# Kernel optimization log

Hardware: AMD Instinct MI355X
Metric: run time of the kernel (lower is better)

Reference implementation:

```python
"""Hybrid bidirectional encoder trunk: DEPTH layers of a single pre-RMSNorm mixer sub-layer with three parallel token mixers
(bidirectional chunked gated DeltaNet, banded windowed GQA with sink logits, dense differential attention), each branch gated
by its own SiLU path, projected to D_MODEL, merged with per-channel sigmoid gates and passed through one output projection.
The same parameters serve two request groups:
  x_prompt (BATCH, SEQ, D_MODEL)        -> y_prompt (BATCH, SEQ, D_MODEL)
  x_sample (DEC_BATCH, DEC_SEQ, D_MODEL) -> y_sample (DEC_BATCH, DEC_SEQ, D_MODEL)
"""
import math
import jax, jax.numpy as jnp
from jax import lax

D_MODEL = 2048
BATCH = 2
SEQ = 16384
DEPTH = 4
DEC_BATCH = 8
DEC_SEQ = 4096

GDN_HEADS = 8
GDN_DK = 128
GDN_DV = 128
GDN_CONV = 3
GDN_CHUNK = 64
GDN_WIDTH = GDN_HEADS * GDN_DV
GDN_CONV_CH = 2 * GDN_HEADS * GDN_DK + GDN_HEADS * GDN_DV
SWA_HEADS = 8
SWA_KV_HEADS = 2
SWA_DH = 128
SWA_WINDOW = 128
SWA_BLOCK = 128
SWA_WIDTH = SWA_HEADS * SWA_DH
DIFF_HEADS = 8
DIFF_DH = 64
DIFF_DV = 2 * DIFF_DH
DIFF_WIDTH = DIFF_HEADS * DIFF_DV
DIFF_QBLOCK = 128
N_BRANCH = 3
BRANCH_WIDTH = GDN_WIDTH
NORM_EPS = 1e-6

IN_SIZES = (
    GDN_CONV_CH,
    GDN_WIDTH,
    2 * GDN_HEADS,
    2 * GDN_HEADS,
    SWA_HEADS * SWA_DH,
    2 * SWA_KV_HEADS * SWA_DH,
    SWA_WIDTH,
    2 * DIFF_HEADS * DIFF_DH,
    2 * DIFF_HEADS * DIFF_DH,
    DIFF_WIDTH,
    DIFF_WIDTH,
    N_BRANCH * D_MODEL,
)
IN_WIDTH = sum(IN_SIZES)


def rms_norm(x, gain):
    xf = x.astype(jnp.float32)
    y = xf * lax.rsqrt(jnp.mean(xf * xf, axis=-1, keepdims=True) + NORM_EPS)
    return (y * gain.astype(jnp.float32)).astype(x.dtype)


def l2_normalize(x):
    return x * lax.rsqrt(jnp.sum(x * x, axis=-1, keepdims=True) + NORM_EPS)


def alibi_slopes(n_heads):
    return jnp.asarray([2.0 ** (-8.0 * (h + 1) / n_heads) for h in range(n_heads)], jnp.float32)


def split_columns(a, sizes):
    idx, acc = [], 0
    for s in sizes[:-1]:
        acc += s
        idx.append(acc)
    return jnp.split(a, idx, axis=-1)


def centred_depthwise_conv(x, w):
    k = w.shape[0]
    pad = k // 2
    t = x.shape[1]
    xp = jnp.pad(x, ((0, 0), (pad, pad), (0, 0)))
    return sum(xp[:, j:j + t] * w[j] for j in range(k))


def gated_delta_chunked(q, k, v, g, beta):
    """One direction of the gated delta rule S_t = a_t (I - b_t k_t k_t^T) S_{t-1} + b_t k_t v_t^T, o_t = S_t^T q_t.
    q,k (B,T,H,DK) float32 (normalised, q scaled); v (B,T,H,DV); g (B,T,H) log decay; beta (B,T,H)."""
    b, t, h, dk = q.shape
    dv = v.shape[-1]
    c = GDN_CHUNK
    n = t // c

    def chunks(a):
        return jnp.moveaxis(a.reshape((b, n, c, h) + a.shape[3:]), 3, 1)

    q, k, v, g, beta = chunks(q), chunks(k), chunks(v), chunks(g), chunks(beta)
    gc = jnp.cumsum(g, axis=-1)
    idx = jnp.arange(c)
    incl = idx[:, None] >= idx[None, :]
    strict = idx[:, None] > idx[None, :]
    decay = jnp.exp(jnp.where(incl, gc[..., :, None] - gc[..., None, :], -jnp.inf))
    kb = k * beta[..., None]
    low = jnp.einsum('bhncd,bhnsd->bhncs', kb, k) * decay * strict
    m = low + jnp.eye(c, dtype=jnp.float32)
    rhs = jnp.concatenate([v * beta[..., None], kb * jnp.exp(gc)[..., None]], axis=-1)
    sol = lax.linalg.triangular_solve(m, rhs, left_side=True, lower=True, unit_diagonal=True)
    u, w = sol[..., :dv], sol[..., dv:]
    qk = jnp.einsum('bhncd,bhnsd->bhncs', q, k) * decay
    q_dec = q * jnp.exp(gc)[..., None]
    g_last = gc[..., -1]
    k_dec = k * jnp.exp(g_last[..., None] - gc)[..., None]

    def step(s, xs):
        q_n, w_n, u_n, qk_n, k_n, gl_n = xs
        v_new = u_n - jnp.einsum('bhcd,bhde->bhce', w_n, s)
        o = jnp.einsum('bhcd,bhde->bhce', q_n, s) + jnp.einsum('bhcs,bhse->bhce', qk_n, v_new)
        s = s * jnp.exp(gl_n)[..., None, None] + jnp.einsum('bhcd,bhce->bhde', k_n, v_new)
        return s, o

    xs = tuple(jnp.moveaxis(a, 2, 0) for a in (q_dec, w, u, qk, k_dec, g_last))
    s0 = jnp.zeros((b, h, dk, dv), jnp.float32)
    _, o = lax.scan(step, s0, xs)
    o = jnp.moveaxis(o, 0, 2)
    return jnp.moveaxis(o, 1, 3).reshape(b, t, h, dv)


def gdn_mixer(qkv, z, beta_raw, a_raw, conv_w, a_log, dt_bias, norm_gain):
    b, t, _ = qkv.shape
    f32 = jnp.float32
    qkv = jax.nn.silu(centred_depthwise_conv(qkv, conv_w)).astype(f32)
    q, k, v = jnp.split(qkv, [GDN_HEADS * GDN_DK, 2 * GDN_HEADS * GDN_DK], axis=-1)
    q = l2_normalize(q.reshape(b, t, GDN_HEADS, GDN_DK)) * (GDN_DK ** -0.5)
    k = l2_normalize(k.reshape(b, t, GDN_HEADS, GDN_DK))
    v = v.reshape(b, t, GDN_HEADS, GDN_DV)
    beta = jax.nn.sigmoid(beta_raw.astype(f32)).reshape(b, t, 2, GDN_HEADS)
    g = -jnp.exp(a_log.astype(f32)) * jax.nn.softplus(a_raw.astype(f32).reshape(b, t, 2, GDN_HEADS) + dt_bias.astype(f32))
    o_fwd = gated_delta_chunked(q, k, v, g[:, :, 0], beta[:, :, 0])
    flip = lambda a: jnp.flip(a, axis=1)
    o_bwd = flip(gated_delta_chunked(flip(q), flip(k), flip(v), flip(g[:, :, 1]), flip(beta[:, :, 1])))
    o = rms_norm(o_fwd + o_bwd, norm_gain).astype(z.dtype)
    return o.reshape(b, t, GDN_WIDTH) * jax.nn.silu(z)


def swa_mixer(q, kv, z, q_gain, k_gain, sink):
    b, t, _ = q.shape
    h, kvh, dh, blk = SWA_HEADS, SWA_KV_HEADS, SWA_DH, SWA_BLOCK
    grp = h // kvh
    nb = t // blk
    q = rms_norm(q.reshape(b, t, h, dh), q_gain)
    k, v = jnp.split(kv, 2, axis=-1)
    k = rms_norm(k.reshape(b, t, kvh, dh), k_gain)
    v = v.reshape(b, t, kvh, dh)

    def neighbourhood(a):
        ap = jnp.pad(a, ((0, 0), (blk, blk), (0, 0), (0, 0)))
        parts = [ap[:, j * blk:j * blk + t].reshape(b, nb, blk, kvh, dh) for j in range(3)]
        return jnp.concatenate(parts, axis=2)

    kb, vb = neighbourhood(k), neighbourhood(v)
    qb = q.reshape(b, nb, blk, kvh, grp, dh)
    s = jnp.einsum('bnqkgd,bnskd->bnkgqs', qb, kb).astype(jnp.float32) * (dh ** -0.5)
    qi = jnp.arange(blk)
    si = jnp.arange(3 * blk)
    rel = si[None, :] - blk - qi[:, None]
    k_pos = jnp.arange(nb)[:, None] * blk - blk + si[None, :]
    valid = (jnp.abs(rel) <= SWA_WINDOW)[None] & ((k_pos >= 0) & (k_pos < t))[:, None, :]
    slopes = alibi_slopes(h).reshape(kvh, grp)
    s = s - slopes[:, :, None, None] * jnp.abs(rel).astype(jnp.float32)
    s = jnp.where(valid[:, None, None], s, -jnp.inf)
    sink_l = sink.astype(jnp.float32).reshape(kvh, grp)[:, :, None, None]
    mx = jnp.maximum(jnp.max(s, axis=-1, keepdims=True), sink_l)
    p = jnp.exp(s - mx)
    p = p / (jnp.sum(p, axis=-1, keepdims=True) + jnp.exp(sink_l - mx))
    o = jnp.einsum('bnkgqs,bnskd->bnqkgd', p.astype(v.dtype), vb)
    return o.reshape(b, t, SWA_WIDTH) * jax.nn.silu(z)


def diff_mixer(q, k, v, z, q_gain, k_gain, lam, norm_gain, lambda_init):
    b, t, _ = q.shape
    h, d, qbk = DIFF_HEADS, DIFF_DH, DIFF_QBLOCK
    nq = t // qbk
    q = rms_norm(q.reshape(b, t, h, 2, d), q_gain)
    k = rms_norm(k.reshape(b, t, h, 2, d), k_gain)
    v = v.reshape(b, t, h, DIFF_DV)
    lf = lam.astype(jnp.float32)
    lmbda = jnp.exp(jnp.sum(lf[0] * lf[1])) - jnp.exp(jnp.sum(lf[2] * lf[3])) + lambda_init
    slopes = alibi_slopes(h)
    k_pos = jnp.arange(t)
    qb = jnp.moveaxis(q.reshape(b, nq, qbk, h, 2, d), 1, 0)

    def block(args):
        q_blk, start = args
        s = jnp.einsum('bqhmd,bshmd->bhmqs', q_blk, k).astype(jnp.float32) * (d ** -0.5)
        q_pos = start + jnp.arange(qbk)
        dist = jnp.abs(q_pos[:, None] - k_pos[None, :]).astype(jnp.float32)
        s = s - slopes[:, None, None, None] * dist
        p = jax.nn.softmax(s, axis=-1)
        a = p[:, :, 0] - lmbda * p[:, :, 1]
        return jnp.einsum('bhqs,bshe->bqhe', a.astype(v.dtype), v)

    o = lax.map(block, (qb, jnp.arange(nq) * qbk))
    o = jnp.moveaxis(o, 0, 1).reshape(b, t, h, DIFF_DV)
    o = rms_norm(o, norm_gain) * (1.0 - lambda_init)
    return o.reshape(b, t, DIFF_WIDTH) * jax.nn.silu(z)


def encoder_layer(x, layer_idx, norm_gain, w_in, conv_w, gdn_a_log, gdn_dt_bias, gdn_norm_gain,
                  swa_q_gain, swa_k_gain, swa_sink, diff_q_gain, diff_k_gain, diff_lambda,
                  diff_norm_gain, w_branch, w_out):
    b, t, _ = x.shape
    hn = rms_norm(x, norm_gain)
    proj = hn @ w_in
    (g_qkv, g_z, g_beta, g_a, s_q, s_kv, s_z, d_q, d_k, d_v, d_z, merge) = split_columns(proj, IN_SIZES)
    y_a = gdn_mixer(g_qkv, g_z, g_beta, g_a, conv_w, gdn_a_log, gdn_dt_bias, gdn_norm_gain)
    y_b = swa_mixer(s_q, s_kv, s_z, swa_q_gain, swa_k_gain, swa_sink)
    lambda_init = 0.8 - 0.6 * math.exp(-0.3 * layer_idx)
    y_c = diff_mixer(d_q, d_k, d_v, d_z, diff_q_gain, diff_k_gain, diff_lambda, diff_norm_gain, lambda_init)
    branches = jnp.stack([y_a, y_b, y_c], axis=2)
    widened = jnp.einsum('btnc,ncd->btnd', branches, w_branch)
    gates = jax.nn.sigmoid(merge.reshape(b, t, N_BRANCH, D_MODEL))
    merged = jnp.sum(gates * widened, axis=2)
    return x + merged @ w_out


def run_trunk(x, norm_gain, w_in, conv_w, gdn_a_log, gdn_dt_bias, gdn_norm_gain, swa_q_gain,
              swa_k_gain, swa_sink, diff_q_gain, diff_k_gain, diff_lambda, diff_norm_gain, w_branch, w_out):
    for l in range(DEPTH):
        x = encoder_layer(x, l, norm_gain[l], w_in[l], conv_w[l], gdn_a_log[l], gdn_dt_bias[l],
                          gdn_norm_gain[l], swa_q_gain[l], swa_k_gain[l], swa_sink[l], diff_q_gain[l],
                          diff_k_gain[l], diff_lambda[l], diff_norm_gain[l], w_branch[l], w_out[l])
    return x


def setup_inputs(seed: int = 0) -> dict:
    key = jax.random.key(seed)
    ks = jax.random.split(key, 20)
    f32 = jnp.float32
    nrm = lambda k, shape: jax.random.normal(k, shape, f32)
    x_prompt = nrm(ks[0], (BATCH, SEQ, D_MODEL))
    x_sample = nrm(ks[1], (DEC_BATCH, DEC_SEQ, D_MODEL))
    norm_gain = 1.0 + 0.02 * nrm(ks[2], (DEPTH, D_MODEL))
    w_in = nrm(ks[3], (DEPTH, D_MODEL, IN_WIDTH)) * (D_MODEL ** -0.5)
    conv_w = nrm(ks[4], (DEPTH, GDN_CONV, GDN_CONV_CH)) * (GDN_CONV ** -0.5)
    gdn_a_log = jnp.log(jax.random.uniform(ks[5], (DEPTH, 2, GDN_HEADS), f32, 1.0, 16.0))
    dt = jnp.exp(jax.random.uniform(ks[6], (DEPTH, 2, GDN_HEADS), f32, math.log(1e-3), math.log(1e-1)))
    gdn_dt_bias = dt + jnp.log(-jnp.expm1(-dt))
    gdn_norm_gain = 1.0 + 0.02 * nrm(ks[7], (DEPTH, GDN_DV))
    swa_q_gain = 1.0 + 0.02 * nrm(ks[8], (DEPTH, SWA_DH))
    swa_k_gain = 1.0 + 0.02 * nrm(ks[9], (DEPTH, SWA_DH))
    swa_sink = 0.5 * nrm(ks[10], (DEPTH, SWA_HEADS))
    diff_q_gain = 1.0 + 0.02 * nrm(ks[11], (DEPTH, DIFF_DH))
    diff_k_gain = 1.0 + 0.02 * nrm(ks[12], (DEPTH, DIFF_DH))
    diff_lambda = 0.1 * nrm(ks[13], (DEPTH, 4, DIFF_DH))
    diff_norm_gain = 1.0 + 0.02 * nrm(ks[14], (DEPTH, DIFF_DV))
    w_branch = nrm(ks[15], (DEPTH, N_BRANCH, BRANCH_WIDTH, D_MODEL)) * (BRANCH_WIDTH ** -0.5)
    w_out = nrm(ks[16], (DEPTH, D_MODEL, D_MODEL)) * ((2.0 * DEPTH * D_MODEL) ** -0.5)
    return {"x_prompt": x_prompt, "x_sample": x_sample, "norm_gain": norm_gain, "w_in": w_in,
            "conv_w": conv_w, "gdn_a_log": gdn_a_log, "gdn_dt_bias": gdn_dt_bias,
            "gdn_norm_gain": gdn_norm_gain, "swa_q_gain": swa_q_gain, "swa_k_gain": swa_k_gain,
            "swa_sink": swa_sink, "diff_q_gain": diff_q_gain, "diff_k_gain": diff_k_gain,
            "diff_lambda": diff_lambda, "diff_norm_gain": diff_norm_gain, "w_branch": w_branch,
            "w_out": w_out}


def reference(x_prompt, x_sample, norm_gain, w_in, conv_w, gdn_a_log, gdn_dt_bias, gdn_norm_gain,
              swa_q_gain, swa_k_gain, swa_sink, diff_q_gain, diff_k_gain, diff_lambda, diff_norm_gain,
              w_branch, w_out):
    y_prompt = run_trunk(x_prompt, norm_gain, w_in, conv_w, gdn_a_log, gdn_dt_bias, gdn_norm_gain,
                         swa_q_gain, swa_k_gain, swa_sink, diff_q_gain, diff_k_gain, diff_lambda,
                         diff_norm_gain, w_branch, w_out)
    y_sample = run_trunk(x_sample, norm_gain, w_in, conv_w, gdn_a_log, gdn_dt_bias, gdn_norm_gain,
                         swa_q_gain, swa_k_gain, swa_sink, diff_q_gain, diff_k_gain, diff_lambda,
                         diff_norm_gain, w_branch, w_out)
    return (y_prompt, y_sample)
```

## Files before the change

kernel.hip:

```cpp
#include <hip/hip_runtime.h>
#include <cstdio>
#include <cstdint>
namespace pg8 {
#define PG8_LAS __attribute__((address_space(3)))
typedef unsigned short bf16_t;
typedef short bf16x8 __attribute__((ext_vector_type(8)));
typedef float f32x4 __attribute__((ext_vector_type(4)));
typedef unsigned u32x4 __attribute__((ext_vector_type(4)));
constexpr int BM = 256, BK = 64, HALF = 128, HTB = HALF * BK * 2  , STAGE_BYTES = 8 * HTB, NXCD = 8, WGM = 8;

__host__ __device__ __forceinline__ int lds_byte(int r, int c) { const int st = (r >> 4) * 2 + (c >> 5), rr = r & 15, cc = c & 31, ob = rr * 64 + cc * 2; return st * 1024 + (ob ^ (((ob >> 9) & 1) << 5)); }
__host__ __device__ __forceinline__ void stage_rc(int b, int& R, int& C) { const int st = b / 1024, sb = b % 1024, swz = sb ^ (((sb >> 9) & 1) << 5); R = (st >> 1) * 16 + swz / 64; C = (st & 1) * 32 + (swz % 64) / 2; }
__host__ __device__ __forceinline__ int perm32(int rho) { const int n = rho >> 4, i = rho & 15; return 8 * (i >> 2) + 4 * n + (i & 3); }

struct Unit { int pm, pn; };
struct Gemm { const bf16_t* A; const bf16_t* Bt; int M, N, K; };

struct StaticOrder {
    int nM, nN, nwg, G, c;
    __host__ __device__ void init(int M, int N, int G_, int c_) { nM = M / BM; nN = N / BM; nwg = nM * nN; G = G_; c = c_; }
    __host__ __device__ bool next(int i, Unit& u) const {
        const long L = (long)i * G + c; if (L >= nwg) return false;
        int wgid = (int)L; { const int q = nwg / NXCD, r = nwg % NXCD, xcd = wgid % NXCD, off = wgid / NXCD; wgid = (xcd < r ? xcd * (q + 1) : r * (q + 1) + (xcd - r) * q) + off; }
        const int nig = WGM * nN, gid = wgid / nig, fm = gid * WGM, gsz = (nM - fm) < WGM ? (nM - fm) : WGM;
        u.pm = fm + ((wgid % nig) % gsz); u.pn = (wgid % nig) / gsz; return true;
    }
    __device__ __forceinline__ void a_ready(const Unit&) const {}
    __device__ __forceinline__ void done(const Unit&) const {}
};

__device__ __forceinline__ unsigned cvt_pk_bf16(float lo, float hi) { unsigned r; asm volatile("v_cvt_pk_bf16_f32 %0, %1, %2" : "=v"(r) : "v"(lo), "v"(hi)); return r; }
__device__ __forceinline__ float sigmoid_f(float v) { return __builtin_amdgcn_rcpf(1.0f + __builtin_amdgcn_exp2f(-1.4426950408889634f * v)); }
__device__ __forceinline__ float bflo(unsigned w) { return __uint_as_float(w << 16); }
__device__ __forceinline__ float bfhi(unsigned w) { return __uint_as_float(w & 0xffff0000u); }

struct EpiProj {
    static constexpr bool PERM = true, AFTER_DRAIN = false;
    bf16_t* O; int ldc; int sig_lo, sig_hi;
    __device__ __forceinline__ void operator()(const f32x4 (&acc)[2][2][4][2], const Unit& u, int wr, int wc, int fr, int fq) const {
        const int row0 = u.pm * BM + wr * 64 + fr, col0 = u.pn * BM + wc * 32 + 8 * fq;
        const bool sig = (u.pn >= sig_lo) && (u.pn < sig_hi);
#pragma unroll
        for (int ai = 0; ai < 2; ++ai)
#pragma unroll
            for (int m = 0; m < 4; ++m) { bf16_t* rowp = O + (size_t)(row0 + ai * HALF + m * 16) * ldc + col0;
#pragma unroll
                for (int bj = 0; bj < 2; ++bj) { f32x4 v0 = acc[ai][bj][m][0], v1 = acc[ai][bj][m][1];
                    if (sig) {
#pragma unroll
                        for (int j = 0; j < 4; ++j) { v0[j] = sigmoid_f(v0[j]); v1[j] = sigmoid_f(v1[j]); } }
                    u32x4 w; w.x = cvt_pk_bf16(v0[0], v0[1]); w.y = cvt_pk_bf16(v0[2], v0[3]); w.z = cvt_pk_bf16(v1[0], v1[1]); w.w = cvt_pk_bf16(v1[2], v1[3]);
                    *(u32x4*)(rowp + bj * HALF) = w; } }
    }
};
template <int STEP> struct EpiMerge {
    static constexpr bool PERM = true, AFTER_DRAIN = false;
    const bf16_t* G; int ldg; float* T; int ldt; bf16_t* O; int ldo;
    __device__ __forceinline__ void operator()(const f32x4 (&acc)[2][2][4][2], const Unit& u, int wr, int wc, int fr, int fq) const {
        const int row0 = u.pm * BM + wr * 64 + fr, col0 = u.pn * BM + wc * 32 + 8 * fq;
#pragma unroll
        for (int ai = 0; ai < 2; ++ai)
#pragma unroll
            for (int m = 0; m < 4; ++m) { const size_t row = (size_t)(row0 + ai * HALF + m * 16);
#pragma unroll
                for (int bj = 0; bj < 2; ++bj) { const int col = col0 + bj * HALF;
                    const u32x4 gw = *(const u32x4*)(G + row * ldg + col);
                    f32x4 v0 = acc[ai][bj][m][0], v1 = acc[ai][bj][m][1];
                    v0[0] *= bflo(gw.x); v0[1] *= bfhi(gw.x); v0[2] *= bflo(gw.y); v0[3] *= bfhi(gw.y);
                    v1[0] *= bflo(gw.z); v1[1] *= bfhi(gw.z); v1[2] *= bflo(gw.w); v1[3] *= bfhi(gw.w);
                    float* tp = T + row * ldt + col;
                    if (STEP >= 1) { v0 = v0 + *(const f32x4*)tp; v1 = v1 + *(const f32x4*)(tp + 4); }
                    if (STEP <= 1) { *(f32x4*)tp = v0; *(f32x4*)(tp + 4) = v1; }
                    else { u32x4 w; w.x = cvt_pk_bf16(v0[0], v0[1]); w.y = cvt_pk_bf16(v0[2], v0[3]); w.z = cvt_pk_bf16(v1[0], v1[1]); w.w = cvt_pk_bf16(v1[2], v1[3]);
                        *(u32x4*)(O + row * ldo + col) = w; }
                    asm volatile("" ::: "memory"); } }
    }
};
struct EpiOut {
    static constexpr bool PERM = false, AFTER_DRAIN = false;
    const float* base; float* out; int ldc;
    __device__ __forceinline__ void operator()(const f32x4 (&acc)[2][2][4][2], const Unit& u, int wr, int wc, int fr, int fq) const {
        const int row0 = u.pm * BM + wr * 64 + fr, col0 = u.pn * BM + wc * 32 + 4 * fq;
#pragma unroll
        for (int ai = 0; ai < 2; ++ai)
#pragma unroll
            for (int m = 0; m < 4; ++m) { const size_t off = (size_t)(row0 + ai * HALF + m * 16) * ldc + col0;
#pragma unroll
                for (int bj = 0; bj < 2; ++bj)
#pragma unroll
                    for (int n = 0; n < 2; ++n) { const f32x4 b = *(const f32x4*)(base + off + bj * HALF + n * 16); *(f32x4*)(out + off + bj * HALF + n * 16) = b + acc[ai][bj][m][n]; } }
    }
};

template <class Epi, class Sched, bool ALIGN_EPI = false, bool SP2 = false>
__device__ __forceinline__ void gemm_phase(PG8_LAS unsigned char* lds, const Gemm g, const Sched& S, const Epi& E) {
    int tid_ = threadIdx.x; asm volatile("" : "+v"(tid_));
    const int tid = tid_, wid = __builtin_amdgcn_readfirstlane(tid >> 6), lane = tid & 63, wr = wid >> 2, wc = wid & 3, fr = lane & 15, fq = lane >> 4;
    const int K = g.K, nt = K / BK;
    unsigned voffA[2], voffB[2];
#pragma unroll
    for (int i = 0; i < 2; ++i) { int R, C; stage_rc(tid * 16 + i * 8192, R, C); const int Rb = Epi::PERM ? ((R & ~31) + perm32(R & 31)) : R;
        voffA[i] = (unsigned)(R * K + C) * 2u; voffB[i] = (unsigned)(Rb * K + C) * 2u; }
    const size_t kstep = (size_t)(BK * 2);
    const size_t hstep = (size_t)HALF * K * 2;
    const size_t tstep = 2 * hstep;
    const unsigned ldsw = (unsigned)wid * 1024u;
    const int aoff = lds_byte(wr * 64 + fr, fq * 8), boff = lds_byte(wc * 32 + fr, fq * 8);
#define PG8_SA(b, h) (((b) * 2 + (h)) * HTB)
#define PG8_SB(b, h) ((4 + (b) * 2 + (h)) * HTB)
#define PG8_STAGE(bufoff, gbase, voff) do { _Pragma("unroll") for (int _i = 0; _i < 2; ++_i) \
        __builtin_amdgcn_global_load_lds((const unsigned*)((const char*)(gbase) + (voff)[_i]), (PG8_LAS unsigned*)(lds + (bufoff) + ldsw + _i * 8192), 16, 0, 0); } while (0)
#define PG8_LDA(dst, b, h) do { _Pragma("unroll") for (int m = 0; m < 4; ++m) _Pragma("unroll") for (int k = 0; k < 2; ++k) dst[m][k] = *(const PG8_LAS bf16x8*)(lds + PG8_SA(b, h) + aoff + m * 2048 + k * 1024); } while (0)
#define PG8_LDB(dst, b, h) do { _Pragma("unroll") for (int n = 0; n < 2; ++n) _Pragma("unroll") for (int k = 0; k < 2; ++k) dst[n][k] = *(const PG8_LAS bf16x8*)(lds + PG8_SB(b, h) + boff + n * 2048 + k * 1024); } while (0)
#define PG8_MMA(ai, bj, At, Bt) do { __builtin_amdgcn_s_setprio(1); _Pragma("unroll") for (int m = 0; m < 4; ++m) _Pragma("unroll") for (int n = 0; n < 2; ++n) _Pragma("unroll") for (int k = 0; k < 2; ++k) \
        acc[ai][bj][m][n] = __builtin_amdgcn_mfma_f32_16x16x32_bf16(Bt[n][k], At[m][k], acc[ai][bj][m][n], 0, 0, 0); __builtin_amdgcn_s_setprio(0); } while (0)
#define PG8_WAIT_V(n) asm volatile("s_waitcnt vmcnt(" #n ")" ::: "memory")
#define PG8_WAIT_L(n) asm volatile("s_waitcnt lgkmcnt(" #n ")" ::: "memory")
#define PG8_BAR __builtin_amdgcn_s_barrier()
#define PG8_SCHED __builtin_amdgcn_sched_barrier(0)
    Unit cur, nxt; int ui = 0;
    if (!S.next(0, cur)) return;
    f32x4 acc[2][2][4][2];
#pragma unroll
    for (int a = 0; a < 2; ++a)
#pragma unroll
        for (int b = 0; b < 2; ++b)
#pragma unroll
            for (int m = 0; m < 4; ++m)
#pragma unroll
                for (int n = 0; n < 2; ++n) acc[a][b][m][n] = (f32x4){0.f, 0.f, 0.f, 0.f};
    bf16x8 At[4][2], B0[2][2], B1[2][2];
    const char* cA = (const char*)g.A + (size_t)cur.pm * tstep; const char* cB = (const char*)g.Bt + (size_t)cur.pn * tstep;
    S.a_ready(cur);
    if constexpr (SP2) {
        PG8_STAGE(PG8_SB(0, 0), cB, voffB); PG8_STAGE(PG8_SB(0, 1), cB + hstep, voffB); PG8_STAGE(PG8_SA(0, 0), cA, voffA); PG8_STAGE(PG8_SA(0, 1), cA + hstep, voffA);
        if (wr == 1) PG8_BAR;
        PG8_WAIT_V(2); PG8_BAR;
        PG8_STAGE(PG8_SB(1, 0), cB + kstep, voffB); PG8_STAGE(PG8_SA(1, 0), cA + kstep, voffA); PG8_STAGE(PG8_SB(1, 1), cB + hstep + kstep, voffB);
        PG8_WAIT_V(6); PG8_BAR;
    } else {
        PG8_STAGE(PG8_SB(0, 0), cB, voffB); PG8_STAGE(PG8_SA(0, 0), cA, voffA); PG8_STAGE(PG8_SB(0, 1), cB + hstep, voffB); PG8_STAGE(PG8_SA(0, 1), cA + hstep, voffA);
        if (wr == 1) PG8_BAR;
        PG8_WAIT_V(4); PG8_BAR;
        PG8_STAGE(PG8_SB(1, 0), cB + kstep, voffB); PG8_STAGE(PG8_SA(1, 0), cA + kstep, voffA); PG8_STAGE(PG8_SB(1, 1), cB + hstep + kstep, voffB);
        PG8_WAIT_V(6); PG8_BAR;
    }
    for (;;) {
        const bool has_next = S.next(ui + 1, nxt);
        const char* nA = has_next ? (const char*)g.A + (size_t)nxt.pm * tstep : cA; const char* nB = has_next ? (const char*)g.Bt + (size_t)nxt.pn * tstep : cB;
        for (int t = 0; t < nt; t += 2) {
            const bool last = (t == nt - 2);
            const char* a1 = cA + (size_t)(t + 1) * kstep;
            const char* a2 = last ? nA : cA + (size_t)(t + 2) * kstep; const char* b2 = last ? nB : cB + (size_t)(t + 2) * kstep;
            const char* a3 = a2 + kstep; const char* b3 = b2 + kstep;
            if (last && has_next) S.a_ready(nxt);
            if constexpr (SP2) {
            PG8_LDB(B0, 0, 0); PG8_LDB(B1, 0, 1); PG8_SCHED; PG8_LDA(At, 0, 0); PG8_STAGE(PG8_SA(1, 1), a1 + hstep, voffA);
            PG8_WAIT_V(8); PG8_WAIT_L(0); PG8_BAR; PG8_MMA(0, 0, At, B0); PG8_MMA(0, 1, At, B1); PG8_BAR; PG8_SCHED;
            PG8_LDA(At, 0, 1); PG8_STAGE(PG8_SB(0, 0), b2, voffB); PG8_STAGE(PG8_SB(0, 1), b2 + hstep, voffB); PG8_STAGE(PG8_SA(0, 0), a2, voffA);
            PG8_WAIT_V(8); PG8_WAIT_L(0); PG8_BAR; PG8_MMA(1, 0, At, B0); PG8_MMA(1, 1, At, B1); PG8_BAR; PG8_SCHED;
            PG8_LDB(B0, 1, 0); PG8_LDB(B1, 1, 1); PG8_SCHED; PG8_LDA(At, 1, 0); PG8_STAGE(PG8_SA(0, 1), a2 + hstep, voffA);
            PG8_WAIT_V(8); PG8_WAIT_L(0); PG8_BAR; PG8_MMA(0, 0, At, B0); PG8_MMA(0, 1, At, B1); PG8_BAR; PG8_SCHED;
            PG8_LDA(At, 1, 1); PG8_STAGE(PG8_SB(1, 0), b3, voffB); PG8_STAGE(PG8_SB(1, 1), b3 + hstep, voffB); PG8_STAGE(PG8_SA(1, 0), a3, voffA);
            PG8_WAIT_V(8); PG8_WAIT_L(0); PG8_BAR; PG8_MMA(1, 0, At, B0); PG8_MMA(1, 1, At, B1); PG8_BAR; PG8_SCHED;
            } else {
            PG8_LDB(B0, 0, 0); PG8_SCHED; PG8_LDA(At, 0, 0); PG8_STAGE(PG8_SA(1, 1), a1 + hstep, voffA);
            PG8_WAIT_L(8); PG8_BAR; PG8_WAIT_L(0); PG8_MMA(0, 0, At, B0); PG8_BAR; PG8_SCHED;
            PG8_LDB(B1, 0, 1); PG8_STAGE(PG8_SB(0, 0), b2, voffB);
            PG8_BAR; PG8_WAIT_L(0); PG8_MMA(0, 1, At, B1); PG8_BAR;
            PG8_LDA(At, 0, 1); PG8_STAGE(PG8_SA(0, 0), a2, voffA);
            PG8_BAR; PG8_WAIT_L(0); PG8_MMA(1, 0, At, B0); PG8_BAR; PG8_SCHED;
            PG8_STAGE(PG8_SB(0, 1), b2 + hstep, voffB);
            PG8_WAIT_V(6); PG8_BAR; PG8_MMA(1, 1, At, B1); PG8_BAR;
            PG8_LDB(B0, 1, 0); PG8_SCHED; PG8_LDA(At, 1, 0); PG8_STAGE(PG8_SA(0, 1), a2 + hstep, voffA);
            PG8_WAIT_L(8); PG8_BAR; PG8_WAIT_L(0); PG8_MMA(0, 0, At, B0); PG8_BAR; PG8_SCHED;
            PG8_LDB(B1, 1, 1); PG8_STAGE(PG8_SB(1, 0), b3, voffB);
            PG8_BAR; PG8_WAIT_L(0); PG8_MMA(0, 1, At, B1); PG8_BAR;
            PG8_LDA(At, 1, 1); PG8_STAGE(PG8_SA(1, 0), a3, voffA);
            PG8_BAR; PG8_WAIT_L(0); PG8_MMA(1, 0, At, B0); PG8_BAR; PG8_SCHED;
            PG8_STAGE(PG8_SB(1, 1), b3 + hstep, voffB);
            PG8_WAIT_V(6); PG8_BAR; PG8_MMA(1, 1, At, B1); PG8_BAR;
            }
        }
        if constexpr (ALIGN_EPI) { if (wr == 0) PG8_BAR; }
        if constexpr (!Epi::AFTER_DRAIN) { E(acc, cur, wr, wc, fr, fq); S.done(cur); }
        if (!has_next) break;
#pragma unroll
        for (int a = 0; a < 2; ++a)
#pragma unroll
            for (int b = 0; b < 2; ++b)
#pragma unroll
                for (int m = 0; m < 4; ++m)
#pragma unroll
                    for (int n = 0; n < 2; ++n) acc[a][b][m][n] = (f32x4){0.f, 0.f, 0.f, 0.f};
        cur = nxt; cA = nA; cB = nB; ++ui;
        if constexpr (ALIGN_EPI) { if (wr == 1) PG8_BAR; }
    }
    PG8_WAIT_V(0);
    if constexpr (!ALIGN_EPI) { if (wr == 0) PG8_BAR; }
    PG8_BAR;
    if constexpr (Epi::AFTER_DRAIN) { E.fused(acc, cur, wr, wc, fr, fq, lds, wid, lane); S.done(cur); }
#undef PG8_SA
#undef PG8_SB
#undef PG8_STAGE
#undef PG8_LDA
#undef PG8_LDB
#undef PG8_MMA
#undef PG8_WAIT_V
#undef PG8_WAIT_L
#undef PG8_BAR
#undef PG8_SCHED
}
}

#define GAS __attribute__((address_space(1)))
#define LAS __attribute__((address_space(3)))
typedef unsigned short bf16;
typedef unsigned v4u __attribute__((ext_vector_type(4)));
typedef unsigned v2u __attribute__((ext_vector_type(2)));
typedef float f32x4 __attribute__((ext_vector_type(4)));
typedef float f32x16 __attribute__((ext_vector_type(16)));
typedef short bf16x8 __attribute__((ext_vector_type(8)));
typedef short s16x4 __attribute__((ext_vector_type(4)));

constexpr int DM = 2048, DEPTH = 4, NTOK = 65536, PASS_ROWS = 16384, NPASS = 4;
constexpr int IN_REAL = 16928, NPROJ = 17152, LDP = NPROJ;
constexpr int C_GQKV = 0, C_GZ = 3072, C_SQ = 4096, C_SKV = 5120, C_SZ = 5632, C_DQ = 6656, C_DK = 7680, C_DV = 8704, C_DZ = 9728, C_GATE = 10752, C_BA = 16896;
constexpr float NORM_EPS = 1e-6f, LOG2E = 1.4426950408889634f;
constexpr int NWAVES = 8, NTHREADS = 512;

constexpr size_t MiB = 1u << 20;
constexpr size_t WS_CTL = 0, CTL_ZERO_BYTES = 1 * MiB;
constexpr size_t WS_WIN = 1 * MiB;
constexpr size_t SZ_WIN_L = (size_t)NPROJ * DM * 2;
constexpr size_t WS_WBR = WS_WIN + 4 * SZ_WIN_L;
constexpr size_t SZ_WBR_1 = (size_t)2048 * 1024 * 2;
constexpr size_t WS_WOUT = WS_WBR + 12 * SZ_WBR_1;
constexpr size_t SZ_WOUT_L = (size_t)DM * DM * 2;
constexpr size_t WS_HN = WS_WOUT + 4 * SZ_WOUT_L;
constexpr size_t WS_PROJ = WS_HN + (size_t)PASS_ROWS * DM * 2;
constexpr size_t WS_Y = WS_PROJ + (size_t)PASS_ROWS * NPROJ * 2;
constexpr size_t SZ_Y1 = (size_t)PASS_ROWS * 1024 * 2;
constexpr size_t WS_GDN = WS_Y + 3 * SZ_Y1;
constexpr int REC_BYTES = 73728, REC_FW = 0, REC_FQ = 16384, REC_FK = 32768, REC_FQK = 49152, REC_FU = 57344, REC_LOAD = 57344;
constexpr size_t WS_GAM = WS_GDN + (size_t)2 * 256 * 8 * REC_BYTES;
constexpr size_t WS_ODIR = WS_GAM + 16384;
constexpr size_t WS_MTMP = WS_ODIR + 2 * SZ_Y1;
constexpr size_t WS_MRG = WS_MTMP + (size_t)PASS_ROWS * DM * 4;
constexpr size_t WS_PARK = WS_MRG + (size_t)PASS_ROWS * DM * 2;
constexpr size_t WS_END = WS_PARK + (size_t)256 * 8 * 64 * 64 * 4;
constexpr int CW_BAR = 4096;
constexpr int CW_QUEUE = 16384;

constexpr int LDS_BYTES = 147456;
constexpr int MISC_OFF = LDS_BYTES - 256;

#define LDS_WAIT() asm volatile("s_waitcnt lgkmcnt(0)" ::: "memory")
#define VM_WAIT() asm volatile("s_waitcnt vmcnt(0)" ::: "memory")
__device__ __forceinline__ float bf2f(bf16 b) { return __uint_as_float(((unsigned)b) << 16); }
__device__ __forceinline__ float bflo(unsigned w) { return __uint_as_float(w << 16); }
__device__ __forceinline__ float bfhi(unsigned w) { return __uint_as_float(w & 0xffff0000u); }
__device__ __forceinline__ unsigned cvtpk(float lo, float hi) { unsigned r; asm volatile("v_cvt_pk_bf16_f32 %0, %1, %2" : "=v"(r) : "v"(lo), "v"(hi)); return r; }
__device__ __forceinline__ bf16 f2bf1(float f) { return (bf16)(cvtpk(f, 0.f) & 0xffffu); }
__device__ __forceinline__ float wave_sum(float v) {
#pragma unroll
    for (int o = 1; o < 64; o <<= 1) v += __shfl_xor(v, o);
    return v;
}
__device__ __forceinline__ float silu_f(float v) { return v / (1.0f + __expf(-v)); }
__device__ __forceinline__ int crow(int r, int hi) { return (r & 3) + 8 * (r >> 2) + 4 * hi; }
#define MFMA32(a, b, c) __builtin_amdgcn_mfma_f32_32x32x16_bf16((a), (b), (c), 0, 0, 0)
#define XB_TMO      128
#define XB_XCNT(j)  (256  + 64 * (j))
#define XB_XSUB(j)  (1280 + 64 * (j))
#define XB_XGEN(j)  (2304 + 64 * (j))
#define XB_TOP      3328
#define XB_TOPGEN   3392
#define XCD_BAR_WORDS 3456
#define XB_SPIN_CAP (1u << 18)

__device__ __forceinline__ unsigned xb_ld(unsigned* p)              { return __hip_atomic_load(p, __ATOMIC_RELAXED, __HIP_MEMORY_SCOPE_AGENT); }
__device__ __forceinline__ unsigned xb_add(unsigned* p, unsigned v) { return __hip_atomic_fetch_add(p, v, __ATOMIC_RELAXED, __HIP_MEMORY_SCOPE_AGENT); }
__device__ __forceinline__ unsigned xb_xcc_id() { return (unsigned)__builtin_amdgcn_s_getreg((3 << 11) | 20) & 0xFu; }
#define XB_SPIN(cond, bar) do { unsigned _sp = 0; while (cond) { __builtin_amdgcn_s_sleep(1); \
    if ((++_sp & 255u) == 0u) { if (xb_ld(&(bar)[XB_TMO])) break; if (_sp > XB_SPIN_CAP) { atomicAdd(&(bar)[XB_TMO], 1u); break; } } } } while (0)

struct XcdBarrier {
    unsigned* bar; unsigned x;
    volatile LAS unsigned* st;
};

__device__ __forceinline__ XcdBarrier xcd_barrier_post(unsigned* bar, volatile LAS unsigned* st) {
    XcdBarrier b; b.bar = bar; b.x = xb_xcc_id(); b.st = st;
    if (threadIdx.x == 0) (void)xb_add(&bar[XB_XCNT(b.x)], 1u);
    return b;
}
__device__ __forceinline__ void xcd_barrier_complete(unsigned* bar, unsigned x, unsigned& nloc, unsigned& nx) {
    const unsigned G = gridDim.x * gridDim.y * gridDim.z;
    unsigned sum, cnt, mine, sp = 0u;
    for (;;) {
        sum = 0u; cnt = 0u; mine = 0u;
#pragma unroll
        for (unsigned j = 0; j < 16; ++j) { const unsigned c = xb_ld(&bar[XB_XCNT(j)]); sum += c; cnt += (c > 0u) ? 1u : 0u; mine = (j == x) ? c : mine; }
        if (sum == G) break;
        __builtin_amdgcn_s_sleep(1);
        if ((++sp & 255u) == 0u) { if (xb_ld(&bar[XB_TMO])) break; if (sp > XB_SPIN_CAP) { atomicAdd(&bar[XB_TMO], 1u); break; } }
    }
    nloc = mine > 0u ? mine : 1u; nx = cnt > 0u ? cnt : 1u;
}

__device__ __forceinline__ void xcd_barrier(const XcdBarrier& b) {
    asm volatile("s_waitcnt vmcnt(0)" ::: "memory");
    __syncthreads();
    if (threadIdx.x == 0) {
        unsigned* bar = b.bar;
        __builtin_amdgcn_s_waitcnt(0);
        unsigned nloc = b.st[0], nx = b.st[1];
        if (nloc == 0u) { xcd_barrier_complete(bar, b.x, nloc, nx); b.st[0] = nloc; b.st[1] = nx; }
        const unsigned old = xb_add(&bar[XB_XSUB(b.x)], 1u);
        const unsigned gen = old / nloc;
        if (old + 1u == (gen + 1u) * nloc) {
            __builtin_amdgcn_fence(__ATOMIC_RELEASE, "agent");
            asm volatile("s_waitcnt vmcnt(0)" ::: "memory");
            const unsigned og = xb_add(&bar[XB_TOP], 1u);
            const unsigned tg = og / nx;
            if (og + 1u == (tg + 1u) * nx) xb_add(&bar[XB_TOPGEN], 1u);
            else XB_SPIN(xb_ld(&bar[XB_TOPGEN]) == tg, bar);
            __builtin_amdgcn_fence(__ATOMIC_ACQUIRE, "agent");
            xb_add(&bar[XB_XGEN(b.x)], 1u);
            asm volatile("s_waitcnt vmcnt(0)" ::: "memory");
        } else {
            XB_SPIN(xb_ld(&bar[XB_XGEN(b.x)]) == gen, bar);
            __builtin_amdgcn_fence(__ATOMIC_ACQUIRE, "agent");
            asm volatile("s_waitcnt vmcnt(0)" ::: "memory");
        }
    }
    __syncthreads();
}
__device__ __forceinline__ void transpose_item(const float* W, int K, int N, bf16* WT, int k0, int n0, int drow0, LAS float* scr, int lane) {
#pragma unroll 8
    for (int i = 0; i < 32; ++i) { const int kk = 2 * i + (lane >> 5); scr[kk * 33 + (lane & 31)] = W[(size_t)(k0 + kk) * N + n0 + (lane & 31)]; }
    LDS_WAIT(); asm volatile("" ::: "memory");
    const int c = lane & 7;
#pragma unroll
    for (int j = 0; j < 4; ++j) { const int n = (lane >> 3) + 8 * j; const LAS float* s = scr + (8 * c) * 33 + n;
        v4u o; o.x = cvtpk(s[0 * 33], s[1 * 33]); o.y = cvtpk(s[2 * 33], s[3 * 33]); o.z = cvtpk(s[4 * 33], s[5 * 33]); o.w = cvtpk(s[6 * 33], s[7 * 33]);
        *(v4u*)(WT + (size_t)(drow0 + n) * K + k0 + 8 * c) = o; }
    LDS_WAIT(); asm volatile("" ::: "memory");
}
__device__ __forceinline__ void phase_prologue(LAS unsigned char* lds, const float* w_in, const float* w_branch, const float* w_out, unsigned char* ws, int gw, int ngw, int wave, int lane) {
    LAS float* scr = (LAS float*)(lds + wave * 16384);
    constexpr int NB_IN = IN_REAL / 32;
    constexpr int I_IN = 32 * NB_IN;
    constexpr int I_BR = 16 * 64;
    constexpr int I_OUT = 32 * 64;
    constexpr int TOT = 4 * I_IN + 12 * I_BR + 4 * I_OUT;
    for (int it = gw; it < TOT; it += ngw) {
        int r = it;
        if (r < 4 * I_IN) { const int l = r / I_IN; r -= l * I_IN; const int kb = r / NB_IN, nb = r % NB_IN, n0 = nb * 32;
            const int drow = (n0 < 4096) ? n0 : ((n0 < 4128) ? (C_BA + (n0 - 4096)) : (n0 - 32));
            transpose_item(w_in + (size_t)l * DM * IN_REAL, DM, IN_REAL, (bf16*)(ws + WS_WIN + (size_t)l * SZ_WIN_L), kb * 64, n0, drow, scr, lane); continue; }
        r -= 4 * I_IN;
        if (r < 12 * I_BR) { const int m = r / I_BR; r -= m * I_BR; const int kb = r / 64, nb = r % 64;
            transpose_item(w_branch + (size_t)m * 1024 * 2048, 1024, 2048, (bf16*)(ws + WS_WBR + (size_t)m * SZ_WBR_1), kb * 64, nb * 32, nb * 32, scr, lane); continue; }
        r -= 12 * I_BR;
        { const int l = r / I_OUT; r -= l * I_OUT; const int kb = r / 64, nb = r % 64;
            transpose_item(w_out + (size_t)l * DM * DM, DM, DM, (bf16*)(ws + WS_WOUT + (size_t)l * SZ_WOUT_L), kb * 64, nb * 32, nb * 32, scr, lane); }
    }
    const v4u z = {0u, 0u, 0u, 0u};
    for (int i = gw * 64 + lane; i < 4 * 57344; i += ngw * 64) { const int l = i / 57344, q = i % 57344;
        *(v4u*)(ws + WS_WIN + (size_t)l * SZ_WIN_L + (size_t)IN_REAL * DM * 2 + (size_t)q * 16) = z; }
}
__device__ __forceinline__ void rms_row(const float* xrow, const float* gain, bf16* orow, int lane) {
    const f32x4* xr = (const f32x4*)xrow + lane; const f32x4* gr = (const f32x4*)gain + lane;
    f32x4 v[8]; float s = 0.f;
#pragma unroll
    for (int j = 0; j < 8; ++j) { v[j] = xr[64 * j]; s += (v[j].x * v[j].x + v[j].y * v[j].y) + (v[j].z * v[j].z + v[j].w * v[j].w); }
    const float rstd = 1.0f / sqrtf(wave_sum(s) * (1.0f / DM) + NORM_EPS);
    v2u* o8 = (v2u*)orow + lane;
#pragma unroll
    for (int j = 0; j < 8; ++j) { const f32x4 g = gr[64 * j]; v2u o; o.x = cvtpk(v[j].x * rstd * g.x, v[j].y * rstd * g.y); o.y = cvtpk(v[j].z * rstd * g.z, v[j].w * rstd * g.w); o8[64 * j] = o; }
}
__device__ __forceinline__ void knorm_row(bf16* prow, const float* swa_k_gain, const float* diff_k_gain, int lane) {
    {
        v2u* p = (v2u*)(prow + C_SKV) + lane; const v2u w = *p;
        float a = bflo(w.x), b = bfhi(w.x), c = bflo(w.y), d = bfhi(w.y);
        float ss = (a * a + b * b) + (c * c + d * d);
#pragma unroll
        for (int o = 1; o < 32; o <<= 1) ss += __shfl_xor(ss, o);
        const float rs = 1.0f / sqrtf(ss * (1.0f / 128.0f) + NORM_EPS);
        const f32x4 g = *((const f32x4*)swa_k_gain + (lane & 31));
        v2u o; o.x = cvtpk(a * rs * g.x, b * rs * g.y); o.y = cvtpk(c * rs * g.z, d * rs * g.w); *p = o;
    }
    {
        v4u* p = (v4u*)(prow + C_DK) + 2 * lane; const v4u w0 = p[0], w1 = p[1];
        float x[16] = {bflo(w0.x), bfhi(w0.x), bflo(w0.y), bfhi(w0.y), bflo(w0.z), bfhi(w0.z), bflo(w0.w), bfhi(w0.w),
                       bflo(w1.x), bfhi(w1.x), bflo(w1.y), bfhi(w1.y), bflo(w1.z), bfhi(w1.z), bflo(w1.w), bfhi(w1.w)};
        float ss = 0.f;
#pragma unroll
        for (int e = 0; e < 16; ++e) ss += x[e] * x[e];
        ss += __shfl_xor(ss, 1); ss += __shfl_xor(ss, 2);
        const float rs = 1.0f / sqrtf(ss * (1.0f / 64.0f) + NORM_EPS);
        const float* g = diff_k_gain + 16 * (lane & 3);
#pragma unroll
        for (int e = 0; e < 16; ++e) x[e] *= rs * g[e];
        v4u o0, o1; o0.x = cvtpk(x[0], x[1]); o0.y = cvtpk(x[2], x[3]); o0.z = cvtpk(x[4], x[5]); o0.w = cvtpk(x[6], x[7]);
        o1.x = cvtpk(x[8], x[9]); o1.y = cvtpk(x[10], x[11]); o1.z = cvtpk(x[12], x[13]); o1.w = cvtpk(x[14], x[15]);
        p[0] = o0; p[1] = o1;
    }
}
__device__ __forceinline__ void gdn_final_row(const bf16* of, const bf16* ob, const bf16* zrow, const float* gain, bf16* yrow, int lane) {
    const v4u* pf = (const v4u*)of + 2 * lane; const v4u* pb = (const v4u*)ob + 2 * lane; const v4u* pz = (const v4u*)zrow + 2 * lane;
    float x[16], z[16];
#pragma unroll
    for (int q = 0; q < 2; ++q) { const v4u a = pf[q], b = pb[q], c = pz[q];
        x[8 * q + 0] = bflo(a.x) + bflo(b.x); x[8 * q + 1] = bfhi(a.x) + bfhi(b.x); x[8 * q + 2] = bflo(a.y) + bflo(b.y); x[8 * q + 3] = bfhi(a.y) + bfhi(b.y);
        x[8 * q + 4] = bflo(a.z) + bflo(b.z); x[8 * q + 5] = bfhi(a.z) + bfhi(b.z); x[8 * q + 6] = bflo(a.w) + bflo(b.w); x[8 * q + 7] = bfhi(a.w) + bfhi(b.w);
        z[8 * q + 0] = bflo(c.x); z[8 * q + 1] = bfhi(c.x); z[8 * q + 2] = bflo(c.y); z[8 * q + 3] = bfhi(c.y);
        z[8 * q + 4] = bflo(c.z); z[8 * q + 5] = bfhi(c.z); z[8 * q + 6] = bflo(c.w); z[8 * q + 7] = bfhi(c.w); }
    float ss = 0.f;
#pragma unroll
    for (int e = 0; e < 16; ++e) ss += x[e] * x[e];
    ss += __shfl_xor(ss, 1); ss += __shfl_xor(ss, 2); ss += __shfl_xor(ss, 4);
    const float rs = 1.0f / sqrtf(ss * (1.0f / 128.0f) + NORM_EPS);
    const float* g = gain + 16 * (lane & 7);
#pragma unroll
    for (int e = 0; e < 16; ++e) x[e] = x[e] * rs * g[e] * silu_f(z[e]);
    v4u o0, o1; o0.x = cvtpk(x[0], x[1]); o0.y = cvtpk(x[2], x[3]); o0.z = cvtpk(x[4], x[5]); o0.w = cvtpk(x[6], x[7]);
    o1.x = cvtpk(x[8], x[9]); o1.y = cvtpk(x[10], x[11]); o1.z = cvtpk(x[12], x[13]); o1.w = cvtpk(x[14], x[15]);
    v4u* py = (v4u*)yrow + 2 * lane; py[0] = o0; py[1] = o1;
}
constexpr int D1_QROW = 0, D1_KROW = 17408, D1_KT = 34816, D1_VT = 53248, D1_LM = 71680, D1_TB = 106496, D1_BETA = 143360, D1_GC = 143872, D1_END = 144384;
constexpr int ROWP = 272, TRP = 144, LMP = 272, TBP = 144;
__device__ __forceinline__ unsigned char* gdn_rec(unsigned char* ws, int d, int ci, int h) { return ws + WS_GDN + (((size_t)d * 256 + ci) * 8 + h) * REC_BYTES; }

__device__ __forceinline__ void gdn_prep_unit(LAS unsigned char* lds, unsigned char* ws, const float* conv_w, const float* a_log, const float* dt_bias,
                                              int l, int Tp, int ci, int h, int tid, int wave, int lane) {
    const bf16* PROJ = (const bf16*)(ws + WS_PROJ);
    const int row0 = ci * 64, tin = row0 % Tp; const bool first = (tin == 0), last = (tin + 64 == Tp);
    LAS float* BETA = (LAS float*)(lds + D1_BETA); LAS float* GC = (LAS float*)(lds + D1_GC);
    if (tid < 128) {
        const int d = tid >> 6, r = tid & 63, c = d ? 63 - r : r;
        const bf16* pr = PROJ + (size_t)(row0 + c) * LDP + C_BA;
        const float braw = bf2f(pr[d * 8 + h]), araw = bf2f(pr[16 + d * 8 + h]);
        const float beta = 1.0f / (1.0f + expf(-braw));
        const float x = araw + dt_bias[(l * 2 + d) * 8 + h];
        const float sp = fmaxf(x, 0.f) + log1pf(expf(-fabsf(x)));
        float gcv = -expf(a_log[(l * 2 + d) * 8 + h]) * sp;
#pragma unroll
        for (int off = 1; off < 64; off <<= 1) { const float t = __shfl_up(gcv, off); if (r >= off) gcv += t; }
        BETA[d * 64 + r] = beta; GC[d * 64 + r] = gcv;
        if (r == 63) ((float*)(ws + WS_GAM))[(d * 256 + ci) * 8 + h] = expf(gcv);
    }
    __syncthreads();
    {
        const int sub = tid & 15, ch0 = sub * 8;
#pragma unroll 1
        for (int rnd = 0; rnd < 6; ++rnd) {
            const int it = rnd * 32 + (tid >> 4), mat = it >> 6, c = it & 63;
            const int chan = mat * 1024 + h * 128 + ch0;
            const bf16* px = PROJ + (size_t)(row0 + c) * LDP + C_GQKV + chan;
            const v4u zz = {0u, 0u, 0u, 0u};
            const v4u x1 = *(const v4u*)px;
            const v4u x0 = (c == 0 && first) ? zz : *(const v4u*)(px - LDP);
            const v4u x2 = (c == 63 && last) ? zz : *(const v4u*)(px + LDP);
            const float* cw = conv_w + (size_t)l * 3 * 3072 + chan;
            const f32x4 w0a = *(const f32x4*)cw, w0b = *(const f32x4*)(cw + 4), w1a = *(const f32x4*)(cw + 3072), w1b = *(const f32x4*)(cw + 3072 + 4), w2a = *(const f32x4*)(cw + 6144), w2b = *(const f32x4*)(cw + 6144 + 4);
            const float w0[8] = {w0a.x, w0a.y, w0a.z, w0a.w, w0b.x, w0b.y, w0b.z, w0b.w}, w1[8] = {w1a.x, w1a.y, w1a.z, w1a.w, w1b.x, w1b.y, w1b.z, w1b.w}, w2[8] = {w2a.x, w2a.y, w2a.z, w2a.w, w2b.x, w2b.y, w2b.z, w2b.w};
            const float a0[8] = {bflo(x0.x), bfhi(x0.x), bflo(x0.y), bfhi(x0.y), bflo(x0.z), bfhi(x0.z), bflo(x0.w), bfhi(x0.w)};
            const float a1[8] = {bflo(x1.x), bfhi(x1.x), bflo(x1.y), bfhi(x1.y), bflo(x1.z), bfhi(x1.z), bflo(x1.w), bfhi(x1.w)};
            const float a2[8] = {bflo(x2.x), bfhi(x2.x), bflo(x2.y), bfhi(x2.y), bflo(x2.z), bfhi(x2.z), bflo(x2.w), bfhi(x2.w)};
            float y[8]; float ss = 0.f;
#pragma unroll
            for (int e = 0; e < 8; ++e) { const float a = a0[e] * w0[e] + a1[e] * w1[e] + a2[e] * w2[e]; y[e] = a / (1.0f + expf(-a)); ss += y[e] * y[e]; }
            if (mat < 2) {
                ss += __shfl_xor(ss, 1); ss += __shfl_xor(ss, 2); ss += __shfl_xor(ss, 4); ss += __shfl_xor(ss, 8);
                float rs = 1.0f / sqrtf(ss + NORM_EPS); if (mat == 0) rs *= 0.08838834764831845f;
#pragma unroll
                for (int e = 0; e < 8; ++e) y[e] *= rs;
            }
            if (mat == 0) {
                v4u o; o.x = cvtpk(y[0], y[1]); o.y = cvtpk(y[2], y[3]); o.z = cvtpk(y[4], y[5]); o.w = cvtpk(y[6], y[7]);
                *(LAS v4u*)(lds + D1_QROW + c * ROWP + ch0 * 2) = o;
                const int t = ch0 >> 5, kk = ch0 & 31, s = kk >> 4, b = (kk >> 3) & 1;
#pragma unroll
                for (int d = 0; d < 2; ++d) { const int r = d ? 63 - c : c; const float e = expf(GC[d * 64 + r]); const int i = r >> 5, rr = r & 31;
                    unsigned char* fb = gdn_rec(ws, d, ci, h) + REC_FQ + (((i * 4 + t) * 2 + s) * 64) * 16 + b * 8;
                    v2u lo, hi2; lo.x = cvtpk(y[0] * e, y[1] * e); lo.y = cvtpk(y[2] * e, y[3] * e); hi2.x = cvtpk(y[4] * e, y[5] * e); hi2.y = cvtpk(y[6] * e, y[7] * e);
                    *(v2u*)(fb + rr * 16) = lo; *(v2u*)(fb + (rr + 32) * 16) = hi2; }
            } else if (mat == 1) {
                v4u o; o.x = cvtpk(y[0], y[1]); o.y = cvtpk(y[2], y[3]); o.z = cvtpk(y[4], y[5]); o.w = cvtpk(y[6], y[7]);
                *(LAS v4u*)(lds + D1_KROW + c * ROWP + ch0 * 2) = o;
#pragma unroll
                for (int e = 0; e < 8; ++e) *(LAS bf16*)(lds + D1_KT + (ch0 + e) * TRP + c * 2) = f2bf1(y[e]);
            } else {
#pragma unroll
                for (int e = 0; e < 8; ++e) *(LAS bf16*)(lds + D1_VT + (ch0 + e) * TRP + c * 2) = f2bf1(y[e]);
            }
        }
    }
    __syncthreads();
    {
        const int r32 = lane & 31, hi = lane >> 5;
#pragma unroll 1
        for (int k = wave; k < 12; k += 8) {
            const int d = k / 6, sel = k % 6;
            int ta, tb; int boff;
            if (sel < 3) { ta = (sel >= 1); tb = (sel == 2); boff = D1_KROW; }
            else { ta = (sel == 5); tb = (sel >= 4); boff = D1_QROW; }
            const int ra = 32 * ta + r32, rb = 32 * tb + r32;
            const int rowa = d ? 63 - ra : ra, rowb = d ? 63 - rb : rb;
            const LAS unsigned char* pa = lds + D1_KROW + rowa * ROWP + hi * 16; const LAS unsigned char* pb = lds + boff + rowb * ROWP + hi * 16;
            f32x16 acc = {0.f, 0.f, 0.f, 0.f, 0.f, 0.f, 0.f, 0.f, 0.f, 0.f, 0.f, 0.f, 0.f, 0.f, 0.f, 0.f};
#pragma unroll
            for (int s = 0; s < 8; ++s) acc = MFMA32(*(const LAS bf16x8*)(pa + s * 32), *(const LAS bf16x8*)(pb + s * 32), acc);
            const int colp = 32 * tb + r32;
            const float gcc = GC[d * 64 + colp];
            if (sel < 3) {
                LAS float* Lm = (LAS float*)(lds + D1_LM + d * 17408);
#pragma unroll
                for (int r = 0; r < 16; ++r) { const int rp = 32 * ta + crow(r, hi);
                    const float v = (rp > colp) ? BETA[d * 64 + rp] * acc[r] * expf(GC[d * 64 + rp] - gcc) : 0.f;
                    Lm[rp * (LMP / 4) + colp] = v; }
            } else {
                float v[16];
#pragma unroll
                for (int r = 0; r < 16; ++r) { const int cp = 32 * ta + crow(r, hi);
                    v[r] = (colp >= cp) ? acc[r] * expf(gcc - GC[d * 64 + cp]) : 0.f; }
                unsigned char* fb = gdn_rec(ws, d, ci, h) + REC_FQK + (((tb * 2 + ta) * 2) * 64 + lane) * 16;
                v4u o0, o1; o0.x = cvtpk(v[0], v[1]); o0.y = cvtpk(v[2], v[3]); o0.z = cvtpk(v[4], v[5]); o0.w = cvtpk(v[6], v[7]);
                o1.x = cvtpk(v[8], v[9]); o1.y = cvtpk(v[10], v[11]); o1.z = cvtpk(v[12], v[13]); o1.w = cvtpk(v[14], v[15]);
                *(v4u*)fb = o0; *(v4u*)(fb + 1024) = o1;
            }
        }
    }
    __syncthreads();
    if (wave < 2) {
        const int d = wave, j = lane;
        const LAS float* Lm = (const LAS float*)(lds + D1_LM + d * 17408);
        const float bj = BETA[d * 64 + j], bgj = bj * expf(GC[d * 64 + j]);
        const int col = d ? 63 - j : j;
        LAS unsigned char* tb = lds + D1_TB + d * 18432 + col * 2;
        float t[64];
#pragma unroll
        for (int r = 0; r < 64; ++r) {
            float a4[4] = {(r == j) ? 1.f : 0.f, 0.f, 0.f, 0.f};
#pragma unroll
            for (int m4 = 0; m4 < (r + 3) / 4; ++m4) { const f32x4 lv = *(const LAS f32x4*)(Lm + r * (LMP / 4) + m4 * 4);
#pragma unroll
                for (int e = 0; e < 4; ++e) if (m4 * 4 + e < r) a4[e] -= lv[e] * t[m4 * 4 + e]; }
            const float a = (a4[0] + a4[1]) + (a4[2] + a4[3]);
            t[r] = a;
            *(LAS bf16*)(tb + r * TBP) = f2bf1(a * bj); *(LAS bf16*)(tb + 9216 + r * TBP) = f2bf1(a * bgj);
        }
    } else {
        const int rr = lane & 31, hh = lane >> 5;
#pragma unroll 1
        for (int f = wave - 2; f < 32; f += 6) {
            const int d = f >> 4, t = (f >> 2) & 3, ip = (f >> 1) & 1, s = f & 1;
            const int c0 = 32 * ip + 16 * s + 4 * hh;
            const float gl = GC[d * 64 + 63];
            const LAS unsigned char* kt = lds + D1_KT + (32 * t + rr) * TRP;
            float ea[4], eb[4];
#pragma unroll
            for (int x = 0; x < 4; ++x) { ea[x] = expf(gl - GC[d * 64 + c0 + x]); eb[x] = expf(gl - GC[d * 64 + c0 + 8 + x]); }
            float ka[4], kb[4];
            if (d == 0) { const v2u wa = *(const LAS v2u*)(kt + c0 * 2), wb = *(const LAS v2u*)(kt + (c0 + 8) * 2);
                ka[0] = bflo(wa.x); ka[1] = bfhi(wa.x); ka[2] = bflo(wa.y); ka[3] = bfhi(wa.y); kb[0] = bflo(wb.x); kb[1] = bfhi(wb.x); kb[2] = bflo(wb.y); kb[3] = bfhi(wb.y); }
            else { const v2u wa = *(const LAS v2u*)(kt + (60 - c0) * 2), wb = *(const LAS v2u*)(kt + (52 - c0) * 2);
                ka[3] = bflo(wa.x); ka[2] = bfhi(wa.x); ka[1] = bflo(wa.y); ka[0] = bfhi(wa.y); kb[3] = bflo(wb.x); kb[2] = bfhi(wb.x); kb[1] = bflo(wb.y); kb[0] = bfhi(wb.y); }
            v4u o; o.x = cvtpk(ka[0] * ea[0], ka[1] * ea[1]); o.y = cvtpk(ka[2] * ea[2], ka[3] * ea[3]); o.z = cvtpk(kb[0] * eb[0], kb[1] * eb[1]); o.w = cvtpk(kb[2] * eb[2], kb[3] * eb[3]);
            *(v4u*)(gdn_rec(ws, d, ci, h) + REC_FK + (((t * 2 + ip) * 2 + s) * 64 + lane) * 16) = o;
        }
    }
    __syncthreads();
    {
        const int r32 = lane & 31, hi = lane >> 5;
#pragma unroll 1
        for (int f = wave; f < 32; f += 8) {
            const int d = f >> 4, kind = (f >> 3) & 1, idx = f & 7;
            const LAS unsigned char* pa; const LAS unsigned char* pb;
            if (kind == 0) { const int i = idx >> 2, w = idx & 3;
                pa = lds + D1_TB + d * 18432 + (32 * i + r32) * TBP + hi * 16; pb = lds + D1_VT + (32 * w + r32) * TRP + hi * 16; }
            else { const int t = idx >> 1, i = idx & 1;
                pa = lds + D1_KT + (32 * t + r32) * TRP + hi * 16; pb = lds + D1_TB + d * 18432 + 9216 + (32 * i + r32) * TBP + hi * 16; }
            f32x16 acc = {0.f, 0.f, 0.f, 0.f, 0.f, 0.f, 0.f, 0.f, 0.f, 0.f, 0.f, 0.f, 0.f, 0.f, 0.f, 0.f};
#pragma unroll
            for (int s = 0; s < 4; ++s) acc = MFMA32(*(const LAS bf16x8*)(pa + s * 32), *(const LAS bf16x8*)(pb + s * 32), acc);
            const float sg = kind ? -1.f : 1.f;
            v4u o0, o1; o0.x = cvtpk(sg * acc[0], sg * acc[1]); o0.y = cvtpk(sg * acc[2], sg * acc[3]); o0.z = cvtpk(sg * acc[4], sg * acc[5]); o0.w = cvtpk(sg * acc[6], sg * acc[7]);
            o1.x = cvtpk(sg * acc[8], sg * acc[9]); o1.y = cvtpk(sg * acc[10], sg * acc[11]); o1.z = cvtpk(sg * acc[12], sg * acc[13]); o1.w = cvtpk(sg * acc[14], sg * acc[15]);
            if (kind == 0) { const int i = idx >> 2, w = idx & 3; unsigned char* fb = gdn_rec(ws, d, ci, h) + REC_FU + ((w * 2 + i) * 64 + lane) * 32; *(v4u*)fb = o0; *(v4u*)(fb + 16) = o1; }
            else { const int t = idx >> 1, i = idx & 1; unsigned char* fb = gdn_rec(ws, d, ci, h) + REC_FW + (((i * 4 + t) * 2) * 64 + lane) * 16; *(v4u*)fb = o0; *(v4u*)(fb + 1024) = o1; }
        }
    }
    __syncthreads();
}
__device__ __forceinline__ bf16x8 pack8(const f32x16& v, int s) {
    v4u w; w.x = cvtpk(v[8 * s + 0], v[8 * s + 1]); w.y = cvtpk(v[8 * s + 2], v[8 * s + 3]); w.z = cvtpk(v[8 * s + 4], v[8 * s + 5]); w.w = cvtpk(v[8 * s + 6], v[8 * s + 7]);
    return __builtin_bit_cast(bf16x8, w);
}
__device__ __forceinline__ void gdn_scan_unit(LAS unsigned char* lds, unsigned char* ws, int Tp, int sq, int h, int d, int tid, int wave, int lane) {
    const int Nc = Tp / 64, cb = sq * Nc;
    bf16* ODIR = (bf16*)(ws + WS_ODIR) + (size_t)d * PASS_ROWS * 1024;
    const float* GAM = (const float*)(ws + WS_GAM);
    if (wave >= 4) {
        const int lt = tid - 256;
        v4u st[14];
        { const v4u* src = (const v4u*)gdn_rec(ws, d, cb + (d ? Nc - 1 : 0), h) + lt;
#pragma unroll
          for (int k = 0; k < 14; ++k) st[k] = src[256 * k];
#pragma unroll
          for (int k = 0; k < 14; ++k) *(LAS v4u*)(lds + (lt + 256 * k) * 16) = st[k]; }
        if (Nc > 1) { const v4u* src = (const v4u*)gdn_rec(ws, d, cb + (d ? Nc - 2 : 1), h) + lt;
#pragma unroll
          for (int k = 0; k < 14; ++k) st[k] = src[256 * k]; }
        __syncthreads();
#pragma unroll 1
        for (int n = 0; n < Nc; ++n) {
            if (n + 1 < Nc) {
#pragma unroll
                for (int k = 0; k < 14; ++k) *(LAS v4u*)(lds + ((n + 1) & 1) * REC_LOAD + (lt + 256 * k) * 16) = st[k];
            }
            if (n + 2 < Nc) { const v4u* src = (const v4u*)gdn_rec(ws, d, cb + (d ? Nc - 3 - n : n + 2), h) + lt;
#pragma unroll
                for (int k = 0; k < 14; ++k) st[k] = src[256 * k]; }
            __syncthreads();
        }
    } else {
        const int w = wave, r32 = lane & 31, hi = lane >> 5;
        f32x16 S[4];
#pragma unroll
        for (int t = 0; t < 4; ++t)
#pragma unroll
            for (int r = 0; r < 16; ++r) S[t][r] = 0.f;
        v4u fu[2][2];
        { const unsigned char* rec = gdn_rec(ws, d, cb + (d ? Nc - 1 : 0), h) + REC_FU;
#pragma unroll
          for (int i = 0; i < 2; ++i) { const v4u* p = (const v4u*)(rec + ((w * 2 + i) * 64 + lane) * 32); fu[i][0] = p[0]; fu[i][1] = p[1]; } }
        __syncthreads();
#pragma unroll 1
        for (int n = 0; n < Nc; ++n) {
            const int cidx = cb + (d ? Nc - 1 - n : n);
            const LAS unsigned char* buf = lds + (n & 1) * REC_LOAD + lane * 16;
            const float gam = GAM[(d * 256 + cidx) * 8 + h];
            bf16x8 Sf[4][2];
#pragma unroll
            for (int t = 0; t < 4; ++t) { Sf[t][0] = pack8(S[t], 0); Sf[t][1] = pack8(S[t], 1); }
            f32x16 V[2];
#pragma unroll
            for (int i = 0; i < 2; ++i) { const v4u a = fu[i][0], b = fu[i][1];
                V[i][0] = bflo(a.x); V[i][1] = bfhi(a.x); V[i][2] = bflo(a.y); V[i][3] = bfhi(a.y); V[i][4] = bflo(a.z); V[i][5] = bfhi(a.z); V[i][6] = bflo(a.w); V[i][7] = bfhi(a.w);
                V[i][8] = bflo(b.x); V[i][9] = bfhi(b.x); V[i][10] = bflo(b.y); V[i][11] = bfhi(b.y); V[i][12] = bflo(b.z); V[i][13] = bfhi(b.z); V[i][14] = bflo(b.w); V[i][15] = bfhi(b.w); }
            if (n + 1 < Nc) { const unsigned char* rec = gdn_rec(ws, d, cb + (d ? Nc - 2 - n : n + 1), h) + REC_FU;
#pragma unroll
                for (int i = 0; i < 2; ++i) { const v4u* p = (const v4u*)(rec + ((w * 2 + i) * 64 + lane) * 32); fu[i][0] = p[0]; fu[i][1] = p[1]; } }
#pragma unroll
            for (int i = 0; i < 2; ++i)
#pragma unroll
                for (int t = 0; t < 4; ++t)
#pragma unroll
                    for (int s = 0; s < 2; ++s) V[i] = MFMA32(*(const LAS bf16x8*)(buf + REC_FW + ((i * 4 + t) * 2 + s) * 1024), Sf[t][s], V[i]);
            bf16x8 Vf[2][2];
#pragma unroll
            for (int i = 0; i < 2; ++i) { Vf[i][0] = pack8(V[i], 0); Vf[i][1] = pack8(V[i], 1); }
            f32x16 O[2];
#pragma unroll
            for (int i = 0; i < 2; ++i) {
#pragma unroll
                for (int r = 0; r < 16; ++r) O[i][r] = 0.f;
#pragma unroll
                for (int t = 0; t < 4; ++t)
#pragma unroll
                    for (int s = 0; s < 2; ++s) O[i] = MFMA32(*(const LAS bf16x8*)(buf + REC_FQ + ((i * 4 + t) * 2 + s) * 1024), Sf[t][s], O[i]);
#pragma unroll
                for (int ip = 0; ip <= i; ++ip)
#pragma unroll
                    for (int s = 0; s < 2; ++s) O[i] = MFMA32(*(const LAS bf16x8*)(buf + REC_FQK + ((i * 2 + ip) * 2 + s) * 1024), Vf[ip][s], O[i]);
            }
#pragma unroll
            for (int t = 0; t < 4; ++t) {
#pragma unroll
                for (int r = 0; r < 16; ++r) S[t][r] *= gam;
#pragma unroll
                for (int ip = 0; ip < 2; ++ip)
#pragma unroll
                    for (int s = 0; s < 2; ++s) S[t] = MFMA32(*(const LAS bf16x8*)(buf + REC_FK + ((t * 2 + ip) * 2 + s) * 1024), Vf[ip][s], S[t]);
            }
#pragma unroll
            for (int i = 0; i < 2; ++i)
#pragma unroll
                for (int r = 0; r < 16; ++r) { const int tau = 64 * n + 32 * i + crow(r, hi); const int trow = sq * Tp + (d ? Tp - 1 - tau : tau);
                    ODIR[(size_t)trow * 1024 + h * 128 + 32 * w + r32] = f2bf1(O[i][r]); }
            __syncthreads();
        }
    }
}
#define KSWZ(row, colB) ((row) * 256 + ((colB) ^ (((row) & 7) << 4)))
#define SBAR() __builtin_amdgcn_sched_barrier(0)
constexpr int AT_V = 0, AT_K = 32768, AT_OST = 0, AT_OST_W = 16896, AT_WS = 8 * AT_OST_W;
constexpr float ATT_THR = 11.5f;
__device__ __forceinline__ int v_st(int k, int c) { const int kk = (k & ~0xC) | ((k & 4) << 1) | ((k & 8) >> 1); return ((kk >> 3) * 4 + (c >> 5)) * 512 + ((kk & 7) * 32 + (c & 31)) * 2; }
__device__ __forceinline__ int v_rd_base(int lane) { return ((lane & 3) << 3) | (((lane >> 2) & 3) << 6) | (((lane >> 4) & 1) << 5) | (((lane >> 5) & 1) << 8); }
constexpr int v_rd_off(int d0, int ks, int half) { return d0 * 512 + ks * 4096 + half * 2048; }
template <int OFF> __device__ __forceinline__ s16x4 tr_read(int vb) {
    s16x4 r; asm volatile("ds_read_b64_tr_b16 %0, %1 offset:%2" : "=&v"(r) : "v"(vb), "i"(OFF) : "memory"); return r;
}
template <int D0> __device__ __forceinline__ void pv_one(f32x16& od, int vb, bf16x8 pa0, bf16x8 pa1, bf16x8 pa2, bf16x8 pa3) {
    const s16x4 l0 = tr_read<v_rd_off(D0, 0, 0)>(vb), h0 = tr_read<v_rd_off(D0, 0, 1)>(vb), l1 = tr_read<v_rd_off(D0, 1, 0)>(vb), h1 = tr_read<v_rd_off(D0, 1, 1)>(vb);
    const s16x4 l2 = tr_read<v_rd_off(D0, 2, 0)>(vb), h2 = tr_read<v_rd_off(D0, 2, 1)>(vb), l3 = tr_read<v_rd_off(D0, 3, 0)>(vb), h3 = tr_read<v_rd_off(D0, 3, 1)>(vb);
    asm volatile("s_waitcnt lgkmcnt(0)" ::: "memory"); SBAR();
#define PK(L, H) (bf16x8){L[0], L[1], L[2], L[3], H[0], H[1], H[2], H[3]}
    od = MFMA32(pa0, PK(l0, h0), od); od = MFMA32(pa1, PK(l1, h1), od); od = MFMA32(pa2, PK(l2, h2), od); od = MFMA32(pa3, PK(l3, h3), od);
#undef PK
}
__device__ __forceinline__ void pv_d0(f32x16* o, int vb, bf16x8 pa0, bf16x8 pa1, bf16x8 pa2, bf16x8 pa3) {
    pv_one<0>(o[0], vb, pa0, pa1, pa2, pa3); pv_one<1>(o[1], vb, pa0, pa1, pa2, pa3); pv_one<2>(o[2], vb, pa0, pa1, pa2, pa3); pv_one<3>(o[3], vb, pa0, pa1, pa2, pa3);
}
template <bool FIXED>
__device__ __forceinline__ float softmax_tile(f32x16& p0, f32x16& p1, float& m_reg, float& l_reg, bf16x8& pa0, bf16x8& pa1, bf16x8& pa2, bf16x8& pa3) {
    float alpha = 1.f;
    if (!FIXED) {
        float pmax = p0[0];
#pragma unroll
        for (int r = 1; r < 16; ++r) pmax = fmaxf(pmax, p0[r]);
#pragma unroll
        for (int r = 0; r < 16; ++r) pmax = fmaxf(pmax, p1[r]);
        { auto rr = __builtin_amdgcn_permlane32_swap(__float_as_uint(pmax), __float_as_uint(pmax), false, false);
          pmax = fmaxf(__uint_as_float(rr[0]), __uint_as_float(rr[1])); }
        if (!__all(pmax - m_reg <= ATT_THR)) { const float mn = fmaxf(m_reg, pmax); alpha = __builtin_amdgcn_exp2f(m_reg - mn); m_reg = mn; }
        const float mn = m_reg;
#pragma unroll
        for (int r = 0; r < 16; ++r) { p0[r] = __builtin_amdgcn_exp2f(p0[r] - mn); p1[r] = __builtin_amdgcn_exp2f(p1[r] - mn); }
    } else {
#pragma unroll
        for (int r = 0; r < 16; ++r) { p0[r] = __builtin_amdgcn_exp2f(p0[r]); p1[r] = __builtin_amdgcn_exp2f(p1[r]); }
    }
    float ps = 0.f;
#pragma unroll
    for (int r = 0; r < 16; ++r) ps += p0[r];
#pragma unroll
    for (int r = 0; r < 16; ++r) ps += p1[r];
    { auto rr = __builtin_amdgcn_permlane32_swap(__float_as_uint(ps), __float_as_uint(ps), false, false);
      ps = __uint_as_float(rr[0]) + __uint_as_float(rr[1]); }
    l_reg = l_reg * alpha + ps;
#define PK4(P, BASE, OUT) do { unsigned a0 = cvtpk(P[BASE + 0], P[BASE + 1]), a1 = cvtpk(P[BASE + 2], P[BASE + 3]);   \
    unsigned b0 = cvtpk(P[BASE + 4], P[BASE + 5]), b1 = cvtpk(P[BASE + 6], P[BASE + 7]);                              \
    auto r0 = __builtin_amdgcn_permlane32_swap(a0, b0, false, false); auto r1 = __builtin_amdgcn_permlane32_swap(a1, b1, false, false); \
    v4u w = {r0[0], r1[0], r0[1], r1[1]}; OUT = __builtin_bit_cast(bf16x8, w); } while (0)
    PK4(p0, 0, pa0); PK4(p0, 8, pa1); PK4(p1, 0, pa2); PK4(p1, 8, pa3);
#undef PK4
    return alpha;
}

struct AttnParams { const float* q_gain; const float* sink; const float* lam; const float* norm_gain; float lambda_init; float bnat; };
#define KSWZ64(row, colB) ((row) * 128 + ((colB) ^ ((((row) >> 1) & 7) << 4)))

template <int MODE, bool FIXED>
__device__ __forceinline__ void attn_unit(LAS unsigned char* lds, unsigned char* ws, const AttnParams& P, int l, int Tp, int sq, int h, int qb, int tid, int wave, int lane) {
    constexpr int NPASS_M = MODE ? 2 : 1, NDD = MODE ? 4 : 8;
    const bf16* PROJ = (const bf16*)(ws + WS_PROJ);
    const int r32 = lane & 31, hi = lane >> 5;
    const int seq0 = sq * Tp, q0 = qb * 256;
    const int qcol = MODE ? C_DQ + h * 128 : C_SQ + h * 128;
    const int kcol = MODE ? C_DK + h * 128 : C_SKV + (h >> 2) * 128;
    const int vcol = MODE ? C_DV + h * 128 : C_SKV + 256 + (h >> 2) * 128;
    const int zcol = MODE ? C_DZ + h * 128 : C_SZ + h * 128;
    int jlo = 0, jhi = Tp / 64;
    const float slope_n = exp2f(-(float)(h + 1)), slope2 = slope_n * LOG2E;
    if (MODE == 0) { jlo = (q0 - 128) / 64; if (jlo < 0) jlo = 0; const int e = (q0 + 384) / 64; if (e < jhi) jhi = e; }
    else {
        float bn = P.bnat; asm volatile("" : "+v"(bn));
        const float dn = (2.0f * bn + logf(2.0f / (1.0f - expf(-slope_n))) + 27.73f) / slope_n;
        const int dk = (dn < 1.0e6f) ? (int)dn + 1 : 1000000;
        const int a = q0 - dk; jlo = a > 0 ? (a >> 6) : 0; const int e = ((q0 + 255 + dk) >> 6) + 1; if (e < jhi) jhi = e;
    }
    LAS unsigned char* V_lds = lds + AT_V; LAS unsigned char* K_lds = lds + AT_K;
    LAS float* wsf = (LAS float*)(lds + AT_WS) + wave * 64; LAS float* li_l = wsf; LAS float* al_l = wsf + 32;
    float* park = (float*)(ws + WS_PARK) + ((size_t)(blockIdx.x * NWAVES + wave) * 64 + lane) * 64;
    const float qpos = (float)(q0 + wave * 32 + r32);
    const int vb0 = (int)(uintptr_t)V_lds + v_rd_base(lane);
    const int sr = tid >> 4, sc = (tid & 15) * 8, vst0 = v_st(sr, sc), vst1 = v_st(32 + sr, sc);
    const int kr1 = tid >> 3, kc1 = (tid & 7) * 8;
    f32x16 o[4]; float l_reg = 0.f;
#pragma unroll 1
    for (int mp = 0; mp < NPASS_M; ++mp) {
        bf16x8 qr[NDD];
        {
            const bf16* qp = PROJ + (size_t)(seq0 + q0 + wave * 32 + r32) * LDP + qcol + mp * 64 + hi * 8;
            float qf[NDD][8]; float ss = 0.f;
#pragma unroll
            for (int d0 = 0; d0 < NDD; ++d0) { const v4u w = *(const v4u*)(qp + d0 * 16);
                qf[d0][0] = bflo(w.x); qf[d0][1] = bfhi(w.x); qf[d0][2] = bflo(w.y); qf[d0][3] = bfhi(w.y); qf[d0][4] = bflo(w.z); qf[d0][5] = bfhi(w.z); qf[d0][6] = bflo(w.w); qf[d0][7] = bfhi(w.w);
#pragma unroll
                for (int e = 0; e < 8; ++e) ss += qf[d0][e] * qf[d0][e]; }
            ss += __shfl_xor(ss, 32);
            const float rs = MODE ? (1.0f / sqrtf(ss * (1.0f / 64.0f) + NORM_EPS)) * (0.125f * LOG2E) : (1.0f / sqrtf(ss * (1.0f / 128.0f) + NORM_EPS)) * (0.08838834764831845f * LOG2E);
#pragma unroll
            for (int d0 = 0; d0 < NDD; ++d0) { const float* g = P.q_gain + d0 * 16 + hi * 8;
                const f32x4 ga = *(const f32x4*)g, gb = *(const f32x4*)(g + 4);
                v4u w; w.x = cvtpk(qf[d0][0] * rs * ga.x, qf[d0][1] * rs * ga.y); w.y = cvtpk(qf[d0][2] * rs * ga.z, qf[d0][3] * rs * ga.w);
                w.z = cvtpk(qf[d0][4] * rs * gb.x, qf[d0][5] * rs * gb.y); w.w = cvtpk(qf[d0][6] * rs * gb.z, qf[d0][7] * rs * gb.w);
                qr[d0] = __builtin_bit_cast(bf16x8, w); }
        }
        float m_reg = (MODE == 0) ? P.sink[h] * LOG2E : -1e30f; l_reg = (MODE == 0) ? (FIXED ? exp2f(P.sink[h] * LOG2E) : 1.f) : 0.f;
#pragma unroll
        for (int d = 0; d < 4; ++d)
#pragma unroll
            for (int r = 0; r < 16; ++r) o[d][r] = 0.f;
        const bf16* Vg = PROJ + (size_t)seq0 * LDP + vcol + sc;
        const bf16* Kg = MODE ? PROJ + (size_t)(seq0 + kr1) * LDP + kcol + mp * 64 + kc1 : PROJ + (size_t)seq0 * LDP + kcol + sc;
        v4u vs0, vs1, ks0, ks1;
#define SLOAD(k0) do { vs0 = *(const v4u*)(Vg + (size_t)((k0) + sr) * LDP); vs1 = *(const v4u*)(Vg + (size_t)((k0) + 32 + sr) * LDP); \
        if (MODE) { ks0 = *(const v4u*)(Kg + (size_t)(k0) * LDP); } \
        else { ks0 = *(const v4u*)(Kg + (size_t)((k0) + sr) * LDP); ks1 = *(const v4u*)(Kg + (size_t)((k0) + 32 + sr) * LDP); } } while (0)
#define SWRITE(b) do { *(LAS v4u*)(V_lds + (b) * 16384 + vst0) = vs0; *(LAS v4u*)(V_lds + (b) * 16384 + vst1) = vs1; \
        if (MODE) { *(LAS v4u*)(K_lds + (b) * 16384 + KSWZ64(kr1, kc1 * 2)) = ks0; } \
        else { *(LAS v4u*)(K_lds + (b) * 16384 + KSWZ(sr, sc * 2)) = ks0; *(LAS v4u*)(K_lds + (b) * 16384 + KSWZ(32 + sr, sc * 2)) = ks1; } } while (0)
        SLOAD(jlo * 64);
#pragma unroll 1
        for (int j = jlo; j < jhi; ++j) {
            const int b = (j - jlo) & 1;
            SWRITE(b);
            if (j + 1 < jhi) SLOAD((j + 1) * 64);
            asm volatile("s_waitcnt lgkmcnt(0)" ::: "memory"); __builtin_amdgcn_s_barrier(); asm volatile("" ::: "memory");
            const LAS unsigned char* Kb = K_lds + b * 16384; const int vb = vb0 + b * 16384;
            const float fi = qpos - (float)(j * 64);
            f32x16 p0, p1;
#pragma unroll
            for (int r = 0; r < 16; ++r) { p0[r] = 0.f; p1[r] = 0.f; }
#pragma unroll
            for (int dd = 0; dd < NDD; ++dd) { const int cb = (dd * 16 + hi * 8) * 2;
                const bf16x8 b0 = MODE ? *(const LAS bf16x8*)(Kb + KSWZ64(r32, cb)) : *(const LAS bf16x8*)(Kb + KSWZ(r32, cb));
                const bf16x8 b1 = MODE ? *(const LAS bf16x8*)(Kb + KSWZ64(32 + r32, cb)) : *(const LAS bf16x8*)(Kb + KSWZ(32 + r32, cb));
                p0 = MFMA32(b0, qr[dd], p0); p1 = MFMA32(b1, qr[dd], p1); }
#pragma unroll
            for (int r = 0; r < 16; ++r) { const float dd0 = fabsf(fi - (float)crow(r, hi)), dd1 = fabsf(fi - (float)(32 + crow(r, hi)));
                p0[r] = fmaf(-slope2, dd0, p0[r]); p1[r] = fmaf(-slope2, dd1, p1[r]);
                if (MODE == 0) { if (dd0 > 128.f) p0[r] = -INFINITY; if (dd1 > 128.f) p1[r] = -INFINITY; } }
            bf16x8 pa0, pa1, pa2, pa3;
            const float alpha = softmax_tile<FIXED>(p0, p1, m_reg, l_reg, pa0, pa1, pa2, pa3);
            if (!FIXED && __any(alpha < 1.f)) { if (hi == 0) al_l[r32] = alpha; asm volatile("s_waitcnt lgkmcnt(0)" ::: "memory");
#pragma unroll
                for (int r = 0; r < 16; ++r) { const float a = al_l[crow(r, hi)];
#pragma unroll
                    for (int d = 0; d < 4; ++d) o[d][r] *= a; } }
            pv_d0(o, vb, pa0, pa1, pa2, pa3);
        }
#undef SLOAD
#undef SWRITE
        asm volatile("s_waitcnt lgkmcnt(0)" ::: "memory"); __builtin_amdgcn_s_barrier(); asm volatile("" ::: "memory");
        if (MODE == 1 && mp == 0) {
            if (hi == 0) li_l[r32] = l_reg;
            asm volatile("s_waitcnt lgkmcnt(0)" ::: "memory");
#pragma unroll
            for (int r4 = 0; r4 < 4; ++r4) { float rl[4];
#pragma unroll
                for (int e = 0; e < 4; ++e) rl[e] = 1.0f / li_l[crow(4 * r4 + e, hi)];
#pragma unroll
                for (int d = 0; d < 4; ++d) { f32x4 t; t.x = o[d][4 * r4] * rl[0]; t.y = o[d][4 * r4 + 1] * rl[1]; t.z = o[d][4 * r4 + 2] * rl[2]; t.w = o[d][4 * r4 + 3] * rl[3];
                    *(f32x4*)(park + d * 16 + 4 * r4) = t; } }
            asm volatile("s_waitcnt lgkmcnt(0)" ::: "memory");
        }
    }
    float lam = 0.f; float lin = P.lambda_init; asm volatile("" : "+v"(lin));
    if (MODE == 1) { const float a = P.lam[lane] * P.lam[64 + lane], bq = P.lam[128 + lane] * P.lam[192 + lane]; lam = expf(wave_sum(a)) - expf(wave_sum(bq)) + lin; }
    LAS float* ost = (LAS float*)(lds + AT_OST + wave * AT_OST_W);
    {
        if (hi == 0) li_l[r32] = l_reg;
        asm volatile("s_waitcnt lgkmcnt(0)" ::: "memory");
#pragma unroll
        for (int r4 = 0; r4 < 4; ++r4) { float rl[4];
#pragma unroll
            for (int e = 0; e < 4; ++e) rl[e] = 1.0f / li_l[crow(4 * r4 + e, hi)];
#pragma unroll
            for (int d = 0; d < 4; ++d) { f32x4 pk = {0.f, 0.f, 0.f, 0.f}; if (MODE == 1) pk = *(const f32x4*)(park + d * 16 + 4 * r4);
#pragma unroll
                for (int e = 0; e < 4; ++e) { float v = o[d][4 * r4 + e] * rl[e]; if (MODE == 1) v = pk[e] - lam * v;
                    ost[crow(4 * r4 + e, hi) * 132 + d * 32 + r32] = v; } } }
    }
    asm volatile("s_waitcnt lgkmcnt(0)" ::: "memory");
    {
        const int row = lane >> 1, half = lane & 1;
        const LAS f32x4* src = (const LAS f32x4*)(ost + row * 132 + half * 64);
        float v[64];
#pragma unroll
        for (int k = 0; k < 16; ++k) { const f32x4 t = src[k]; v[4 * k] = t.x; v[4 * k + 1] = t.y; v[4 * k + 2] = t.z; v[4 * k + 3] = t.w; }
        const size_t grow = (size_t)(seq0 + q0 + wave * 32 + row);
        float rs = 1.f;
        if (MODE == 1) { float ss = 0.f;
#pragma unroll
            for (int e = 0; e < 64; ++e) ss += v[e] * v[e];
            ss += __shfl_xor(ss, 1); rs = (1.0f / sqrtf(ss * (1.0f / 128.0f) + NORM_EPS)) * (1.0f - lin); }
        const v4u* zp = (const v4u*)(PROJ + grow * LDP + zcol + half * 64);
        bf16* yb = (bf16*)(ws + WS_Y + (MODE ? 2 : 1) * SZ_Y1) + grow * 1024 + h * 128 + half * 64;
#pragma unroll
        for (int k = 0; k < 8; ++k) { const v4u zw = zp[k];
            const float z[8] = {bflo(zw.x), bfhi(zw.x), bflo(zw.y), bfhi(zw.y), bflo(zw.z), bfhi(zw.z), bflo(zw.w), bfhi(zw.w)};
            float y[8];
#pragma unroll
            for (int e = 0; e < 8; ++e) { float g = 1.f; if (MODE == 1) g = P.norm_gain[half * 64 + 8 * k + e]; y[e] = v[8 * k + e] * rs * g * silu_f(z[e]); }
            v4u w; w.x = cvtpk(y[0], y[1]); w.y = cvtpk(y[2], y[3]); w.z = cvtpk(y[4], y[5]); w.w = cvtpk(y[6], y[7]);
            *(v4u*)(yb + 8 * k) = w; }
    }
    asm volatile("s_waitcnt lgkmcnt(0)" ::: "memory"); __builtin_amdgcn_s_barrier(); asm volatile("" ::: "memory");
}
#ifndef ONLY_PHASE
#define ONLY_PHASE -1
#endif
#ifndef ONLY_SUB
#define ONLY_SUB -1
#endif
#define PH4_ON(k) (ONLY_SUB < 0 || ONLY_SUB == (k))
#define PH_ON(k) (ONLY_PHASE < 0 || ONLY_PHASE == (k))
#ifndef MK_PER_PHASE
#define MK_PER_PHASE 0
#endif
constexpr int N_ITER = DEPTH * NPASS, PH_PER_IT = 7, N_PHASES = 1 + N_ITER * PH_PER_IT;
struct Args { const float* in[17]; float* out; unsigned char* ws; int ph_lo, ph_hi; };
#define WG_SYNC_LDS() do { asm volatile("s_waitcnt lgkmcnt(0)" ::: "memory"); __builtin_amdgcn_s_barrier(); asm volatile("" ::: "memory"); } while (0)

__global__ void __launch_bounds__(NTHREADS, 2) fwd_kernel(Args args) {
    extern __shared__ __attribute__((aligned(16))) unsigned char lds_raw[];
    LAS unsigned char* lds = (LAS unsigned char*)lds_raw;
    volatile LAS unsigned* MISC = (volatile LAS unsigned*)(lds + MISC_OFF);
    const int tid0 = threadIdx.x;
    const int G = gridDim.x, bx = blockIdx.x, ngw = G * NWAVES;
    unsigned char* ws = args.ws;
    unsigned* ctl = (unsigned*)(ws + WS_CTL);
    if (tid0 < 64) MISC[tid0] = 0u;
    __syncthreads();
    XcdBarrier bar; bar.bar = ctl + CW_BAR; bar.x = 0; bar.st = nullptr;
    if (!MK_PER_PHASE) bar = xcd_barrier_post(ctl + CW_BAR, MISC + 8);
    const int lo = args.ph_lo, hi = args.ph_hi;
#define IN(k) (lo <= (k) && (k) < hi)
#define LAUNDER_TID() int tid = tid0; asm volatile("" : "+v"(tid)); const int lane = tid & 63, wave = __builtin_amdgcn_readfirstlane(tid >> 6), gw = bx * NWAVES + wave; (void)lane; (void)gw
#define SEAM(k) do { if (!MK_PER_PHASE && IN(k) && IN((k) + 1)) xcd_barrier(bar); } while (0)

    const __attribute__((address_space(4))) unsigned char* kargs = (const __attribute__((address_space(4))) unsigned char*)__builtin_amdgcn_kernarg_segment_ptr();
#define INP(k) ([&]() { const __attribute__((address_space(4))) unsigned char* kp_ = kargs; asm volatile("" : "+s"(kp_)); return *(const float* const __attribute__((address_space(4)))*)(kp_ + 8 * (k)); }())
#define x_prompt INP(0)
#define x_sample INP(1)
#define norm_gain INP(2)
#define w_in INP(3)
#define conv_w INP(4)
#define a_log INP(5)
#define dt_bias INP(6)
#define gdn_norm_gain INP(7)
#define swa_q_gain INP(8)
#define swa_k_gain INP(9)
#define swa_sink INP(10)
#define diff_q_gain INP(11)
#define diff_k_gain INP(12)
#define diff_lambda INP(13)
#define diff_norm_gain INP(14)
#define w_branch INP(15)
#define w_out INP(16)

    if (PH_ON(0) && IN(0)) { LAUNDER_TID(); phase_prologue(lds, w_in, w_branch, w_out, ws, gw, ngw, wave, lane); __syncthreads(); }
    SEAM(0);

    bf16* HN = (bf16*)(ws + WS_HN); bf16* PROJ = (bf16*)(ws + WS_PROJ); bf16* MRG = (bf16*)(ws + WS_MRG);
#pragma unroll 1
    for (int it = 0; it < N_ITER; ++it) {
        const int l = it >> 2, p = it & 3, pb = 1 + it * PH_PER_IT;
        const int Tp = (p < 2) ? 16384 : 4096, nseq = PASS_ROWS / Tp;
#define XIN() ((l == 0) ? ((p < 2) ? x_prompt + (size_t)p * PASS_ROWS * DM : x_sample + (size_t)(p - 2) * PASS_ROWS * DM) : (const float*)args.out + (size_t)p * PASS_ROWS * DM)

        if (PH_ON(1) && IN(pb + 0)) { LAUNDER_TID(); const float* xin = XIN(); const float* ng = norm_gain + l * DM; for (int m = gw; m < PASS_ROWS; m += ngw) rms_row(xin + (size_t)m * DM, ng, HN + (size_t)m * DM, lane); }
        SEAM(pb + 0);
        if (PH_ON(2) && IN(pb + 1)) {
            pg8::Gemm g{HN, (const bf16*)(ws + WS_WIN + (size_t)l * SZ_WIN_L), PASS_ROWS, NPROJ, DM}; pg8::StaticOrder S; S.init(PASS_ROWS, NPROJ, G, bx);
            pg8::EpiProj E{PROJ, LDP, C_GATE / 256, C_BA / 256};
            pg8::gemm_phase<pg8::EpiProj, pg8::StaticOrder, true, true>(lds, g, S, E);
        }
        SEAM(pb + 1);
        if (PH_ON(3) && IN(pb + 2)) {
            LAUNDER_TID();
            { const float* cw = conv_w; const float* al = a_log; const float* db = dt_bias;
              for (int u = bx; u < 2048; u += G) gdn_prep_unit(lds, ws, cw, al, db, l, Tp, u >> 3, u & 7, tid, wave, lane); }
            { const float* skg = swa_k_gain + l * 128; const float* dkg = diff_k_gain + l * 64;
              for (int m = gw; m < PASS_ROWS; m += ngw) knorm_row(PROJ + (size_t)m * LDP, skg, dkg, lane); }
        }
        SEAM(pb + 2);
        if (PH_ON(4) && IN(pb + 3)) {
            const int nchain = nseq * 16, nqb = Tp / 256, nblk = nseq * 8 * nqb, total = nchain + 2 * nblk;
            float bd, bs;
            const float* dqg = diff_q_gain + l * 64; const float* sqg = swa_q_gain + l * 128;
            { int ln_ = tid0; asm volatile("" : "+v"(ln_)); const int ln = ln_ & 63; const float* dkg = diff_k_gain + l * 64; const float* skg = swa_k_gain + l * 128;
              float gq = fabsf(dqg[ln]), gk = fabsf(dkg[ln]);
              float sq_ = fmaxf(fabsf(sqg[ln]), fabsf(sqg[64 + ln])), sk_ = fmaxf(fabsf(skg[ln]), fabsf(skg[64 + ln]));
#pragma unroll
              for (int o = 1; o < 64; o <<= 1) { gq = fmaxf(gq, __shfl_xor(gq, o)); gk = fmaxf(gk, __shfl_xor(gk, o)); sq_ = fmaxf(sq_, __shfl_xor(sq_, o)); sk_ = fmaxf(sk_, __shfl_xor(sk_, o)); }
              bd = 8.0f * gq * gk * 1.02f; bs = 11.3137085f * sq_ * sk_ * 1.02f; }
            const bool fixd = (bd * LOG2E < 60.f) && (bd == bd), fixs = (bs * LOG2E < 60.f) && (bs == bs);
#define UNIFORM_F(x) __builtin_bit_cast(float, __builtin_amdgcn_readfirstlane(__builtin_bit_cast(int, (float)(x))))
            AttnParams PD{dqg, nullptr, diff_lambda + l * 256, diff_norm_gain + l * 128, UNIFORM_F(0.8f - 0.6f * expf(-0.3f * (float)l)), UNIFORM_F(bd)};
            AttnParams PS{sqg, swa_sink + l * 8, nullptr, nullptr, 0.f, UNIFORM_F(bs)};
#pragma unroll 1
            for (;;) {
                LAUNDER_TID();
                if (tid == 0) MISC[0] = __hip_atomic_fetch_add(ctl + CW_QUEUE + it * 64, 1u, __ATOMIC_RELAXED, __HIP_MEMORY_SCOPE_AGENT);
                __syncthreads();
                const int item = (int)MISC[0];
                __syncthreads();
                if (item >= total) break;
                if (PH4_ON(0) && item < nchain) { gdn_scan_unit(lds, ws, Tp, item >> 4, (item >> 1) & 7, item & 1, tid, wave, lane); }
                else if (PH4_ON(1) && item < nchain + nblk) { const int u = item - nchain, per = nseq * nqb;
                    const int hh = 7 - u / per, rr = u % per, sq = rr / nqb, qb = rr % nqb;
                    if (fixd) attn_unit<1, true>(lds, ws, PD, l, Tp, sq, hh, qb, tid, wave, lane); else attn_unit<1, false>(lds, ws, PD, l, Tp, sq, hh, qb, tid, wave, lane); }
                else if (PH4_ON(2)) { const int u = item - nchain - nblk;
                    if (fixs) attn_unit<0, true>(lds, ws, PS, l, Tp, u / (8 * nqb), (u / nqb) & 7, u % nqb, tid, wave, lane); else attn_unit<0, false>(lds, ws, PS, l, Tp, u / (8 * nqb), (u / nqb) & 7, u % nqb, tid, wave, lane); }
                __syncthreads();
            }
        }
        SEAM(pb + 3);
        if (PH_ON(5) && IN(pb + 4)) {
            LAUNDER_TID();
            const bf16* OD = (const bf16*)(ws + WS_ODIR);
            const float* gng = gdn_norm_gain + l * 128;
            for (int m = gw; m < PASS_ROWS; m += ngw)
                gdn_final_row(OD + (size_t)m * 1024, OD + (size_t)(PASS_ROWS + m) * 1024, PROJ + (size_t)m * LDP + C_GZ, gng, (bf16*)(ws + WS_Y) + (size_t)m * 1024, lane);
        }
        SEAM(pb + 4);
        if (PH_ON(6) && IN(pb + 5)) {
            pg8::StaticOrder S; S.init(PASS_ROWS, DM, G, bx);
            unsigned char* wsp = ws;
            if (PH4_ON(0)) { pg8::Gemm g{(const bf16*)(wsp + WS_Y), (const bf16*)(wsp + WS_WBR + (size_t)(l * 3 + 0) * SZ_WBR_1), PASS_ROWS, DM, 1024};
              pg8::EpiMerge<0> E{(const bf16*)(wsp + WS_PROJ) + C_GATE, LDP, (float*)(wsp + WS_MTMP), DM, (bf16*)(wsp + WS_MRG), DM}; pg8::gemm_phase<pg8::EpiMerge<0>, pg8::StaticOrder, true, true>(lds, g, S, E); }
            asm volatile("" : "+s"(wsp) :: "memory");
            if (PH4_ON(1)) { pg8::Gemm g{(const bf16*)(wsp + WS_Y + SZ_Y1), (const bf16*)(wsp + WS_WBR + (size_t)(l * 3 + 1) * SZ_WBR_1), PASS_ROWS, DM, 1024};
              pg8::EpiMerge<1> E{(const bf16*)(wsp + WS_PROJ) + C_GATE + DM, LDP, (float*)(wsp + WS_MTMP), DM, (bf16*)(wsp + WS_MRG), DM}; pg8::gemm_phase<pg8::EpiMerge<1>, pg8::StaticOrder, true, true>(lds, g, S, E); }
            asm volatile("" : "+s"(wsp) :: "memory");
            if (PH4_ON(2)) { pg8::Gemm g{(const bf16*)(wsp + WS_Y + 2 * SZ_Y1), (const bf16*)(wsp + WS_WBR + (size_t)(l * 3 + 2) * SZ_WBR_1), PASS_ROWS, DM, 1024};
              pg8::EpiMerge<2> E{(const bf16*)(wsp + WS_PROJ) + C_GATE + 2 * DM, LDP, (float*)(wsp + WS_MTMP), DM, (bf16*)(wsp + WS_MRG), DM}; pg8::gemm_phase<pg8::EpiMerge<2>, pg8::StaticOrder, true, true>(lds, g, S, E); }
        }
        SEAM(pb + 5);
        if (PH_ON(7) && IN(pb + 6)) {
            pg8::Gemm g{MRG, (const bf16*)(ws + WS_WOUT + (size_t)l * SZ_WOUT_L), PASS_ROWS, DM, DM}; pg8::StaticOrder S; S.init(PASS_ROWS, DM, G, bx);
            pg8::EpiOut E{XIN(), args.out + (size_t)p * PASS_ROWS * DM, DM};
            pg8::gemm_phase<pg8::EpiOut, pg8::StaticOrder, true, true>(lds, g, S, E);
        }
    }
#undef IN
#undef SEAM
#undef XIN
#undef x_prompt
#undef x_sample
#undef norm_gain
#undef w_in
#undef conv_w
#undef a_log
#undef dt_bias
#undef gdn_norm_gain
#undef swa_q_gain
#undef swa_k_gain
#undef swa_sink
#undef diff_q_gain
#undef diff_k_gain
#undef diff_lambda
#undef diff_norm_gain
#undef w_branch
#undef w_out
#undef INP
}

extern "C" void kernel_launch(void* const* d_in, const int* in_sizes, int n_in, void* d_out, int out_size, void* d_ws, size_t ws_size, hipStream_t stream) {
    static int grid = 0;
    if (grid == 0) {
        if (n_in != 17 || in_sizes[0] != 2 * 16384 * DM || in_sizes[1] != 8 * 4096 * DM || out_size != NTOK * DM || ws_size < WS_END) {
            fprintf(stderr, "kernel_launch: shape mismatch (n_in %d, in0 %d, in1 %d, out %d, ws %zu, need %zu); nothing launched\n", n_in, n_in > 0 ? in_sizes[0] : -1, n_in > 1 ? in_sizes[1] : -1, out_size, ws_size, (size_t)WS_END);
            grid = -1; return; }
        int dev = 0, cus = 0, per_cu = 0;
        if (hipGetDevice(&dev) != hipSuccess || hipDeviceGetAttribute(&cus, hipDeviceAttributeMultiprocessorCount, dev) != hipSuccess) { fprintf(stderr, "kernel_launch: device query failed\n"); grid = -1; return; }
        if (hipFuncSetAttribute((const void*)fwd_kernel, hipFuncAttributeMaxDynamicSharedMemorySize, LDS_BYTES) != hipSuccess) { fprintf(stderr, "kernel_launch: hipFuncSetAttribute(%d B LDS) failed\n", LDS_BYTES); grid = -1; return; }
        if (hipOccupancyMaxActiveBlocksPerMultiprocessor(&per_cu, (const void*)fwd_kernel, NTHREADS, LDS_BYTES) != hipSuccess || per_cu < 1)
            fprintf(stderr, "kernel_launch: note: occupancy query reports %d workgroups per CU\n", per_cu);
        (void)hipGetLastError();
        grid = cus;
    }
    if (grid < 0) return;
    if (hipMemsetAsync((char*)d_ws + WS_CTL, 0, CTL_ZERO_BYTES, stream) != hipSuccess) { fprintf(stderr, "kernel_launch: memset failed\n"); return; }
    Args a{};
    for (int i = 0; i < 17; ++i) a.in[i] = (const float*)d_in[i];
    a.out = (float*)d_out; a.ws = (unsigned char*)d_ws;
#if MK_PER_PHASE
    for (int k = 0; k < N_PHASES; ++k) { a.ph_lo = k; a.ph_hi = k + 1; hipLaunchKernelGGL(fwd_kernel, dim3(grid), dim3(NTHREADS), LDS_BYTES, stream, a); }
#else
    a.ph_lo = 0; a.ph_hi = N_PHASES;
    hipLaunchKernelGGL(fwd_kernel, dim3(grid), dim3(NTHREADS), LDS_BYTES, stream, a);
#endif
    const hipError_t le = hipPeekAtLastError();
    if (le != hipSuccess) fprintf(stderr, "kernel_launch: launch failed: %s\n", hipGetErrorName(le));
}
```

Baseline: 37.82 ms.

## Split diff-attention into partial units, pipeline GDN scan loads, use bf16 merge temp

Several unrelated changes land together. Dense differential attention is split into per-head partial work items whose partial outputs and denominators go to a workspace and are combined in the final-row phase, to balance the work queue. The GDN scan now triple-buffers its record loads with gamma stored inside each record, and restructures its MFMA issue with sched barriers. The merge epilogue keeps its running temp in bf16 instead of f32, wave reductions use ds_swizzle and permlane32_swap, and some loops get more unrolling. The bf16 temp adds rounding error across the three branch accumulations, and DUP_PHASE/NREP repetition hooks appear that may be debug scaffolding.

Result: faster. 36.99 ms (-2.2%).

```diff
diff --git a/kernel.hip b/kernel.hip
--- a/kernel.hip
+++ b/kernel.hip
@@ -29,7 +29,9 @@
     __device__ __forceinline__ void done(const Unit&) const {}
 };
 
-__device__ __forceinline__ unsigned cvt_pk_bf16(float lo, float hi) { unsigned r; asm volatile("v_cvt_pk_bf16_f32 %0, %1, %2" : "=v"(r) : "v"(lo), "v"(hi)); return r; }
+typedef float f32x2_c __attribute__((ext_vector_type(2)));
+typedef __bf16 bf16x2_c __attribute__((ext_vector_type(2)));
+__device__ __forceinline__ unsigned cvt_pk_bf16(float lo, float hi) { const f32x2_c v = {lo, hi}; const bf16x2_c b = __builtin_convertvector(v, bf16x2_c); return __builtin_bit_cast(unsigned, b); }
 __device__ __forceinline__ float sigmoid_f(float v) { return __builtin_amdgcn_rcpf(1.0f + __builtin_amdgcn_exp2f(-1.4426950408889634f * v)); }
 __device__ __forceinline__ float bflo(unsigned w) { return __uint_as_float(w << 16); }
 __device__ __forceinline__ float bfhi(unsigned w) { return __uint_as_float(w & 0xffff0000u); }
@@ -55,7 +57,7 @@
 };
 template <int STEP> struct EpiMerge {
     static constexpr bool PERM = true, AFTER_DRAIN = false;
-    const bf16_t* G; int ldg; float* T; int ldt; bf16_t* O; int ldo;
+    const bf16_t* G; int ldg; bf16_t* T; int ldt; bf16_t* O; int ldo;
     __device__ __forceinline__ void operator()(const f32x4 (&acc)[2][2][4][2], const Unit& u, int wr, int wc, int fr, int fq) const {
         const int row0 = u.pm * BM + wr * 64 + fr, col0 = u.pn * BM + wc * 32 + 8 * fq;
 #pragma unroll
@@ -68,11 +70,11 @@
                     f32x4 v0 = acc[ai][bj][m][0], v1 = acc[ai][bj][m][1];
                     v0[0] *= bflo(gw.x); v0[1] *= bfhi(gw.x); v0[2] *= bflo(gw.y); v0[3] *= bfhi(gw.y);
                     v1[0] *= bflo(gw.z); v1[1] *= bfhi(gw.z); v1[2] *= bflo(gw.w); v1[3] *= bfhi(gw.w);
-                    float* tp = T + row * ldt + col;
-                    if (STEP >= 1) { v0 = v0 + *(const f32x4*)tp; v1 = v1 + *(const f32x4*)(tp + 4); }
-                    if (STEP <= 1) { *(f32x4*)tp = v0; *(f32x4*)(tp + 4) = v1; }
-                    else { u32x4 w; w.x = cvt_pk_bf16(v0[0], v0[1]); w.y = cvt_pk_bf16(v0[2], v0[3]); w.z = cvt_pk_bf16(v1[0], v1[1]); w.w = cvt_pk_bf16(v1[2], v1[3]);
-                        *(u32x4*)(O + row * ldo + col) = w; }
+                    if (STEP >= 1) { const u32x4 tw = *(const u32x4*)(T + row * ldt + col);
+                        v0[0] += bflo(tw.x); v0[1] += bfhi(tw.x); v0[2] += bflo(tw.y); v0[3] += bfhi(tw.y);
+                        v1[0] += bflo(tw.z); v1[1] += bfhi(tw.z); v1[2] += bflo(tw.w); v1[3] += bfhi(tw.w); }
+                    u32x4 w; w.x = cvt_pk_bf16(v0[0], v0[1]); w.y = cvt_pk_bf16(v0[2], v0[3]); w.z = cvt_pk_bf16(v1[0], v1[1]); w.w = cvt_pk_bf16(v1[2], v1[3]);
+                    if (STEP <= 1) *(u32x4*)(T + row * ldt + col) = w; else *(u32x4*)(O + row * ldo + col) = w;
                     asm volatile("" ::: "memory"); } }
     }
 };
@@ -242,31 +244,41 @@
 constexpr size_t WS_Y = WS_PROJ + (size_t)PASS_ROWS * NPROJ * 2;
 constexpr size_t SZ_Y1 = (size_t)PASS_ROWS * 1024 * 2;
 constexpr size_t WS_GDN = WS_Y + 3 * SZ_Y1;
-constexpr int REC_BYTES = 73728, REC_FW = 0, REC_FQ = 16384, REC_FK = 32768, REC_FQK = 49152, REC_FU = 57344, REC_LOAD = 57344;
+constexpr int REC_BYTES = 73728, REC_FW = 0, REC_FQ = 16384, REC_FK = 32768, REC_FQK = 49152, REC_FU = 57344, REC_LOAD = 57344, REC_GAM = REC_FQK + 2048;
 constexpr size_t WS_GAM = WS_GDN + (size_t)2 * 256 * 8 * REC_BYTES;
 constexpr size_t WS_ODIR = WS_GAM + 16384;
 constexpr size_t WS_MTMP = WS_ODIR + 2 * SZ_Y1;
 constexpr size_t WS_MRG = WS_MTMP + (size_t)PASS_ROWS * DM * 4;
 constexpr size_t WS_PARK = WS_MRG + (size_t)PASS_ROWS * DM * 2;
-constexpr size_t WS_END = WS_PARK + (size_t)256 * 8 * 64 * 64 * 4;
+constexpr size_t WS_PART = WS_PARK + (size_t)256 * 8 * 64 * 64 * 4;
+constexpr int PART_SLOTS = 640;
+constexpr size_t WS_PARTL = WS_PART + (size_t)PART_SLOTS * 2 * 256 * 128 * 4;
+constexpr size_t WS_END = WS_PARTL + (size_t)PART_SLOTS * 2 * 256 * 4;
 constexpr int CW_BAR = 4096;
 constexpr int CW_QUEUE = 16384;
 
-constexpr int LDS_BYTES = 147456;
-constexpr int MISC_OFF = LDS_BYTES - 256;
+constexpr int LDS_BYTES = 159744;
+constexpr int MISC_OFF = LDS_BYTES - 512;
 
 #define LDS_WAIT() asm volatile("s_waitcnt lgkmcnt(0)" ::: "memory")
 #define VM_WAIT() asm volatile("s_waitcnt vmcnt(0)" ::: "memory")
 __device__ __forceinline__ float bf2f(bf16 b) { return __uint_as_float(((unsigned)b) << 16); }
 __device__ __forceinline__ float bflo(unsigned w) { return __uint_as_float(w << 16); }
 __device__ __forceinline__ float bfhi(unsigned w) { return __uint_as_float(w & 0xffff0000u); }
-__device__ __forceinline__ unsigned cvtpk(float lo, float hi) { unsigned r; asm volatile("v_cvt_pk_bf16_f32 %0, %1, %2" : "=v"(r) : "v"(lo), "v"(hi)); return r; }
+typedef float f32x2_t __attribute__((ext_vector_type(2)));
+typedef __bf16 bf16x2_t __attribute__((ext_vector_type(2)));
+__device__ __forceinline__ unsigned cvtpk(float lo, float hi) { const f32x2_t v = {lo, hi}; const bf16x2_t b = __builtin_convertvector(v, bf16x2_t); return __builtin_bit_cast(unsigned, b); }
 __device__ __forceinline__ bf16 f2bf1(float f) { return (bf16)(cvtpk(f, 0.f) & 0xffffu); }
-__device__ __forceinline__ float wave_sum(float v) {
-#pragma unroll
-    for (int o = 1; o < 64; o <<= 1) v += __shfl_xor(v, o);
-    return v;
-}
+template <int O> __device__ __forceinline__ float xshfl(float v) {
+    static_assert(O >= 1 && O <= 16, "xshfl: in-half xor only");
+    return __builtin_bit_cast(float, __builtin_amdgcn_ds_swizzle(__builtin_bit_cast(int, v), 0x1F | (O << 10)));
+}
+__device__ __forceinline__ float half_sum(float v) {
+    auto rr = __builtin_amdgcn_permlane32_swap(__float_as_uint(v), __float_as_uint(v), false, false); return __uint_as_float(rr[0]) + __uint_as_float(rr[1]); }
+__device__ __forceinline__ float half_max(float v) {
+    auto rr = __builtin_amdgcn_permlane32_swap(__float_as_uint(v), __float_as_uint(v), false, false); return fmaxf(__uint_as_float(rr[0]), __uint_as_float(rr[1])); }
+__device__ __forceinline__ float wave_sum(float v) { v += xshfl<1>(v); v += xshfl<2>(v); v += xshfl<4>(v); v += xshfl<8>(v); v += xshfl<16>(v); return half_sum(v); }
+__device__ __forceinline__ float wave_max(float v) { v = fmaxf(v, xshfl<1>(v)); v = fmaxf(v, xshfl<2>(v)); v = fmaxf(v, xshfl<4>(v)); v = fmaxf(v, xshfl<8>(v)); v = fmaxf(v, xshfl<16>(v)); return half_max(v); }
 __device__ __forceinline__ float silu_f(float v) { return v / (1.0f + __expf(-v)); }
 __device__ __forceinline__ int crow(int r, int hi) { return (r & 3) + 8 * (r >> 2) + 4 * hi; }
 #define MFMA32(a, b, c) __builtin_amdgcn_mfma_f32_32x32x16_bf16((a), (b), (c), 0, 0, 0)
@@ -386,8 +398,7 @@
         v2u* p = (v2u*)(prow + C_SKV) + lane; const v2u w = *p;
         float a = bflo(w.x), b = bfhi(w.x), c = bflo(w.y), d = bfhi(w.y);
         float ss = (a * a + b * b) + (c * c + d * d);
-#pragma unroll
-        for (int o = 1; o < 32; o <<= 1) ss += __shfl_xor(ss, o);
+        ss += xshfl<1>(ss); ss += xshfl<2>(ss); ss += xshfl<4>(ss); ss += xshfl<8>(ss); ss += xshfl<16>(ss);
         const float rs = 1.0f / sqrtf(ss * (1.0f / 128.0f) + NORM_EPS);
         const f32x4 g = *((const f32x4*)swa_k_gain + (lane & 31));
         v2u o; o.x = cvtpk(a * rs * g.x, b * rs * g.y); o.y = cvtpk(c * rs * g.z, d * rs * g.w); *p = o;
@@ -399,7 +410,7 @@
         float ss = 0.f;
 #pragma unroll
         for (int e = 0; e < 16; ++e) ss += x[e] * x[e];
-        ss += __shfl_xor(ss, 1); ss += __shfl_xor(ss, 2);
+        ss += xshfl<1>(ss); ss += xshfl<2>(ss);
         const float rs = 1.0f / sqrtf(ss * (1.0f / 64.0f) + NORM_EPS);
         const float* g = diff_k_gain + 16 * (lane & 3);
 #pragma unroll
@@ -421,7 +432,7 @@
     float ss = 0.f;
 #pragma unroll
     for (int e = 0; e < 16; ++e) ss += x[e] * x[e];
-    ss += __shfl_xor(ss, 1); ss += __shfl_xor(ss, 2); ss += __shfl_xor(ss, 4);
+    ss += xshfl<1>(ss); ss += xshfl<2>(ss); ss += xshfl<4>(ss);
     const float rs = 1.0f / sqrtf(ss * (1.0f / 128.0f) + NORM_EPS);
     const float* g = gain + 16 * (lane & 7);
 #pragma unroll
@@ -429,6 +440,20 @@
     v4u o0, o1; o0.x = cvtpk(x[0], x[1]); o0.y = cvtpk(x[2], x[3]); o0.z = cvtpk(x[4], x[5]); o0.w = cvtpk(x[6], x[7]);
     o1.x = cvtpk(x[8], x[9]); o1.y = cvtpk(x[10], x[11]); o1.z = cvtpk(x[12], x[13]); o1.w = cvtpk(x[14], x[15]);
     v4u* py = (v4u*)yrow + 2 * lane; py[0] = o0; py[1] = o1;
+}
+__device__ __forceinline__ void diff_final_row(const unsigned char* ws, int slot0, int np, int rr, float lam, float lambda_init, const bf16* zrow, const float* gain, bf16* yrow, int lane) {
+    typedef float f32x2v __attribute__((ext_vector_type(2)));
+    const float* PO = (const float*)(ws + WS_PART); const float* PL = (const float*)(ws + WS_PARTL);
+    f32x2v o0 = {0.f, 0.f}, o1 = {0.f, 0.f}; float l0 = 0.f, l1 = 0.f;
+    for (int p = 0; p < np; ++p) { const int s = slot0 + p;
+        o0 += *(const f32x2v*)(PO + ((size_t)(s * 2 + 0) * 256 + rr) * 128 + 2 * lane); o1 += *(const f32x2v*)(PO + ((size_t)(s * 2 + 1) * 256 + rr) * 128 + 2 * lane);
+        l0 += PL[(s * 2 + 0) * 256 + rr]; l1 += PL[(s * 2 + 1) * 256 + rr]; }
+    const float r0 = 1.0f / l0, r1 = lam / l1;
+    const float a = o0.x * r0 - o1.x * r1, b = o0.y * r0 - o1.y * r1;
+    const float rs = (1.0f / sqrtf(wave_sum(a * a + b * b) * (1.0f / 128.0f) + NORM_EPS)) * (1.0f - lambda_init);
+    const unsigned zw = *(const unsigned*)(zrow + 2 * lane);
+    const float ya = a * rs * gain[2 * lane] * silu_f(bflo(zw)), yb = b * rs * gain[2 * lane + 1] * silu_f(bfhi(zw));
+    *(unsigned*)(yrow + 2 * lane) = cvtpk(ya, yb);
 }
 constexpr int D1_QROW = 0, D1_KROW = 17408, D1_KT = 34816, D1_VT = 53248, D1_LM = 71680, D1_TB = 106496, D1_BETA = 143360, D1_GC = 143872, D1_END = 144384;
 constexpr int ROWP = 272, TRP = 144, LMP = 272, TBP = 144;
@@ -450,12 +475,12 @@
 #pragma unroll
         for (int off = 1; off < 64; off <<= 1) { const float t = __shfl_up(gcv, off); if (r >= off) gcv += t; }
         BETA[d * 64 + r] = beta; GC[d * 64 + r] = gcv;
-        if (r == 63) ((float*)(ws + WS_GAM))[(d * 256 + ci) * 8 + h] = expf(gcv);
+        if (r == 63) *(float*)(gdn_rec(ws, d, ci, h) + REC_GAM) = expf(gcv);
     }
     __syncthreads();
     {
         const int sub = tid & 15, ch0 = sub * 8;
-#pragma unroll 1
+#pragma unroll 3
         for (int rnd = 0; rnd < 6; ++rnd) {
             const int it = rnd * 32 + (tid >> 4), mat = it >> 6, c = it & 63;
             const int chan = mat * 1024 + h * 128 + ch0;
@@ -474,7 +499,7 @@
 #pragma unroll
             for (int e = 0; e < 8; ++e) { const float a = a0[e] * w0[e] + a1[e] * w1[e] + a2[e] * w2[e]; y[e] = a / (1.0f + expf(-a)); ss += y[e] * y[e]; }
             if (mat < 2) {
-                ss += __shfl_xor(ss, 1); ss += __shfl_xor(ss, 2); ss += __shfl_xor(ss, 4); ss += __shfl_xor(ss, 8);
+                ss += xshfl<1>(ss); ss += xshfl<2>(ss); ss += xshfl<4>(ss); ss += xshfl<8>(ss);
                 float rs = 1.0f / sqrtf(ss + NORM_EPS); if (mat == 0) rs *= 0.08838834764831845f;
 #pragma unroll
                 for (int e = 0; e < 8; ++e) y[e] *= rs;
@@ -600,33 +625,27 @@
     v4u w; w.x = cvtpk(v[8 * s + 0], v[8 * s + 1]); w.y = cvtpk(v[8 * s + 2], v[8 * s + 3]); w.z = cvtpk(v[8 * s + 4], v[8 * s + 5]); w.w = cvtpk(v[8 * s + 6], v[8 * s + 7]);
     return __builtin_bit_cast(bf16x8, w);
 }
+#define SCAN_BAR() do { asm volatile("s_waitcnt lgkmcnt(0)" ::: "memory"); __builtin_amdgcn_s_barrier(); asm volatile("" ::: "memory"); } while (0)
+constexpr int SC_BUF = REC_BYTES;
 __device__ __forceinline__ void gdn_scan_unit(LAS unsigned char* lds, unsigned char* ws, int Tp, int sq, int h, int d, int tid, int wave, int lane) {
     const int Nc = Tp / 64, cb = sq * Nc;
     bf16* ODIR = (bf16*)(ws + WS_ODIR) + (size_t)d * PASS_ROWS * 1024;
-    const float* GAM = (const float*)(ws + WS_GAM);
+#define SC_SRC(n) ((const unsigned char*)gdn_rec(ws, d, cb + (d ? Nc - 1 - (n) : (n)), h))
     if (wave >= 4) {
         const int lt = tid - 256;
-        v4u st[14];
-        { const v4u* src = (const v4u*)gdn_rec(ws, d, cb + (d ? Nc - 1 : 0), h) + lt;
-#pragma unroll
-          for (int k = 0; k < 14; ++k) st[k] = src[256 * k];
-#pragma unroll
-          for (int k = 0; k < 14; ++k) *(LAS v4u*)(lds + (lt + 256 * k) * 16) = st[k]; }
-        if (Nc > 1) { const v4u* src = (const v4u*)gdn_rec(ws, d, cb + (d ? Nc - 2 : 1), h) + lt;
-#pragma unroll
-          for (int k = 0; k < 14; ++k) st[k] = src[256 * k]; }
-        __syncthreads();
+#define SC_LOAD(st, n) do { const unsigned char* src_ = SC_SRC(n); _Pragma("unroll") for (int k = 0; k < 18; ++k) st[k] = *(const v4u*)(src_ + (lt + 256 * k) * 16); } while (0)
+#define SC_WRITE(st, b) do { _Pragma("unroll") for (int k = 0; k < 18; ++k) *(LAS v4u*)(lds + (b) * SC_BUF + (lt + 256 * k) * 16) = st[k]; } while (0)
+        v4u s0[18], s1[18];
+        SC_LOAD(s0, 0); SC_WRITE(s0, 0);
+        if (1 < Nc) SC_LOAD(s1, 1);
+        if (2 < Nc) SC_LOAD(s0, 2);
+        SCAN_BAR();
+#define SC_STEP(n, st) do { if ((n) < Nc) { if ((n) + 1 < Nc) SC_WRITE(st, ((n) + 1) & 1); if ((n) + 3 < Nc) SC_LOAD(st, (n) + 3); SCAN_BAR(); } } while (0)
 #pragma unroll 1
-        for (int n = 0; n < Nc; ++n) {
-            if (n + 1 < Nc) {
-#pragma unroll
-                for (int k = 0; k < 14; ++k) *(LAS v4u*)(lds + ((n + 1) & 1) * REC_LOAD + (lt + 256 * k) * 16) = st[k];
-            }
-            if (n + 2 < Nc) { const v4u* src = (const v4u*)gdn_rec(ws, d, cb + (d ? Nc - 3 - n : n + 2), h) + lt;
-#pragma unroll
-                for (int k = 0; k < 14; ++k) st[k] = src[256 * k]; }
-            __syncthreads();
-        }
+        for (int n = 0; n < Nc; n += 2) { SC_STEP(n, s1); SC_STEP(n + 1, s0); }
+#undef SC_STEP
+#undef SC_WRITE
+#undef SC_LOAD
     } else {
         const int w = wave, r32 = lane & 31, hi = lane >> 5;
         f32x16 S[4];
@@ -634,67 +653,94 @@
         for (int t = 0; t < 4; ++t)
 #pragma unroll
             for (int r = 0; r < 16; ++r) S[t][r] = 0.f;
-        v4u fu[2][2];
-        { const unsigned char* rec = gdn_rec(ws, d, cb + (d ? Nc - 1 : 0), h) + REC_FU;
-#pragma unroll
-          for (int i = 0; i < 2; ++i) { const v4u* p = (const v4u*)(rec + ((w * 2 + i) * 64 + lane) * 32); fu[i][0] = p[0]; fu[i][1] = p[1]; } }
-        __syncthreads();
+        const __amdgpu_buffer_rsrc_t orsrc = __builtin_amdgcn_make_buffer_rsrc((void*)(ODIR + (size_t)(sq * Tp) * 1024 + h * 128 + 32 * w), 0, 0x7fffffff, 0x00020000);
+        SCAN_BAR();
 #pragma unroll 1
         for (int n = 0; n < Nc; ++n) {
-            const int cidx = cb + (d ? Nc - 1 - n : n);
-            const LAS unsigned char* buf = lds + (n & 1) * REC_LOAD + lane * 16;
-            const float gam = GAM[(d * 256 + cidx) * 8 + h];
+            const LAS unsigned char* buf = lds + (n & 1) * SC_BUF + lane * 16;
+            const float gam = *(const LAS float*)(lds + (n & 1) * SC_BUF + REC_GAM);
+#define LDF(off) (*(const LAS bf16x8*)(buf + (off)))
+#define FWO(i, t, s) (REC_FW + (((i) * 4 + (t)) * 2 + (s)) * 1024)
+#define FQO(i, t, s) (REC_FQ + (((i) * 4 + (t)) * 2 + (s)) * 1024)
+#define FKO(t, ip, s) (REC_FK + (((t) * 2 + (ip)) * 2 + (s)) * 1024)
+#define FQKO(i, ip, s) (REC_FQK + (((i) * 2 + (ip)) * 2 + (s)) * 1024)
+            bf16x8 A[8], B[8];
+#pragma unroll
+            for (int e = 0; e < 8; ++e) { A[e] = LDF(FWO(e & 1, e >> 2, (e >> 1) & 1)); B[e] = LDF(FWO(e & 1, 2 + (e >> 2), (e >> 1) & 1)); }
+            v4u ua[2], ub[2];
+#pragma unroll
+            for (int i = 0; i < 2; ++i) { const LAS v4u* pu = (const LAS v4u*)(lds + (n & 1) * SC_BUF + REC_FU + ((w * 2 + i) * 64 + lane) * 32); ua[i] = pu[0]; ub[i] = pu[1]; }
+            __builtin_amdgcn_sched_barrier(0);
             bf16x8 Sf[4][2];
 #pragma unroll
             for (int t = 0; t < 4; ++t) { Sf[t][0] = pack8(S[t], 0); Sf[t][1] = pack8(S[t], 1); }
             f32x16 V[2];
 #pragma unroll
-            for (int i = 0; i < 2; ++i) { const v4u a = fu[i][0], b = fu[i][1];
+            for (int i = 0; i < 2; ++i) { const v4u a = ua[i], b = ub[i];
                 V[i][0] = bflo(a.x); V[i][1] = bfhi(a.x); V[i][2] = bflo(a.y); V[i][3] = bfhi(a.y); V[i][4] = bflo(a.z); V[i][5] = bfhi(a.z); V[i][6] = bflo(a.w); V[i][7] = bfhi(a.w);
                 V[i][8] = bflo(b.x); V[i][9] = bfhi(b.x); V[i][10] = bflo(b.y); V[i][11] = bfhi(b.y); V[i][12] = bflo(b.z); V[i][13] = bfhi(b.z); V[i][14] = bflo(b.w); V[i][15] = bfhi(b.w); }
-            if (n + 1 < Nc) { const unsigned char* rec = gdn_rec(ws, d, cb + (d ? Nc - 2 - n : n + 1), h) + REC_FU;
-#pragma unroll
-                for (int i = 0; i < 2; ++i) { const v4u* p = (const v4u*)(rec + ((w * 2 + i) * 64 + lane) * 32); fu[i][0] = p[0]; fu[i][1] = p[1]; } }
+            __builtin_amdgcn_sched_barrier(0);
+#pragma unroll
+            for (int e = 0; e < 8; ++e) V[e & 1] = MFMA32(A[e], Sf[e >> 2][(e >> 1) & 1], V[e & 1]);
+            __builtin_amdgcn_sched_barrier(0);
+#pragma unroll
+            for (int e = 0; e < 8; ++e) A[e] = LDF(FQO(e & 1, e >> 2, (e >> 1) & 1));
+            __builtin_amdgcn_sched_barrier(0);
+#pragma unroll
+            for (int e = 0; e < 8; ++e) V[e & 1] = MFMA32(B[e], Sf[2 + (e >> 2)][(e >> 1) & 1], V[e & 1]);
+            __builtin_amdgcn_sched_barrier(0);
+#pragma unroll
+            for (int e = 0; e < 8; ++e) B[e] = LDF(FQO(e & 1, 2 + (e >> 2), (e >> 1) & 1));
+            __builtin_amdgcn_sched_barrier(0);
+            f32x16 O[2];
 #pragma unroll
             for (int i = 0; i < 2; ++i)
 #pragma unroll
-                for (int t = 0; t < 4; ++t)
-#pragma unroll
-                    for (int s = 0; s < 2; ++s) V[i] = MFMA32(*(const LAS bf16x8*)(buf + REC_FW + ((i * 4 + t) * 2 + s) * 1024), Sf[t][s], V[i]);
+                for (int r = 0; r < 16; ++r) O[i][r] = 0.f;
+#pragma unroll
+            for (int e = 0; e < 8; ++e) O[e & 1] = MFMA32(A[e], Sf[e >> 2][(e >> 1) & 1], O[e & 1]);
+            __builtin_amdgcn_sched_barrier(0);
+#pragma unroll
+            for (int e = 0; e < 8; ++e) A[e] = LDF(FKO(e & 3, 0, e >> 2));
             bf16x8 Vf[2][2];
 #pragma unroll
             for (int i = 0; i < 2; ++i) { Vf[i][0] = pack8(V[i], 0); Vf[i][1] = pack8(V[i], 1); }
-            f32x16 O[2];
-#pragma unroll
-            for (int i = 0; i < 2; ++i) {
-#pragma unroll
-                for (int r = 0; r < 16; ++r) O[i][r] = 0.f;
-#pragma unroll
-                for (int t = 0; t < 4; ++t)
-#pragma unroll
-                    for (int s = 0; s < 2; ++s) O[i] = MFMA32(*(const LAS bf16x8*)(buf + REC_FQ + ((i * 4 + t) * 2 + s) * 1024), Sf[t][s], O[i]);
-#pragma unroll
-                for (int ip = 0; ip <= i; ++ip)
-#pragma unroll
-                    for (int s = 0; s < 2; ++s) O[i] = MFMA32(*(const LAS bf16x8*)(buf + REC_FQK + ((i * 2 + ip) * 2 + s) * 1024), Vf[ip][s], O[i]);
-            }
-#pragma unroll
-            for (int t = 0; t < 4; ++t) {
+#pragma unroll
+            for (int t = 0; t < 4; ++t)
 #pragma unroll
                 for (int r = 0; r < 16; ++r) S[t][r] *= gam;
-#pragma unroll
-                for (int ip = 0; ip < 2; ++ip)
-#pragma unroll
-                    for (int s = 0; s < 2; ++s) S[t] = MFMA32(*(const LAS bf16x8*)(buf + REC_FK + ((t * 2 + ip) * 2 + s) * 1024), Vf[ip][s], S[t]);
-            }
-#pragma unroll
-            for (int i = 0; i < 2; ++i)
-#pragma unroll
-                for (int r = 0; r < 16; ++r) { const int tau = 64 * n + 32 * i + crow(r, hi); const int trow = sq * Tp + (d ? Tp - 1 - tau : tau);
-                    ODIR[(size_t)trow * 1024 + h * 128 + 32 * w + r32] = f2bf1(O[i][r]); }
-            __syncthreads();
-        }
-    }
+            __builtin_amdgcn_sched_barrier(0);
+#pragma unroll
+            for (int e = 0; e < 8; ++e) O[e & 1] = MFMA32(B[e], Sf[2 + (e >> 2)][(e >> 1) & 1], O[e & 1]);
+            __builtin_amdgcn_sched_barrier(0);
+#pragma unroll
+            for (int e = 0; e < 8; ++e) B[e] = LDF(FKO(e & 3, 1, e >> 2));
+            __builtin_amdgcn_sched_barrier(0);
+#pragma unroll
+            for (int e = 0; e < 8; ++e) S[e & 3] = MFMA32(A[e], Vf[0][e >> 2], S[e & 3]);
+            __builtin_amdgcn_sched_barrier(0);
+            A[0] = LDF(FQKO(0, 0, 0)); A[1] = LDF(FQKO(1, 0, 0)); A[2] = LDF(FQKO(0, 0, 1)); A[3] = LDF(FQKO(1, 0, 1)); A[4] = LDF(FQKO(1, 1, 0)); A[5] = LDF(FQKO(1, 1, 1));
+            __builtin_amdgcn_sched_barrier(0);
+#pragma unroll
+            for (int e = 0; e < 8; ++e) S[e & 3] = MFMA32(B[e], Vf[1][e >> 2], S[e & 3]);
+            __builtin_amdgcn_sched_barrier(0);
+            O[0] = MFMA32(A[0], Vf[0][0], O[0]); O[1] = MFMA32(A[1], Vf[0][0], O[1]); O[0] = MFMA32(A[2], Vf[0][1], O[0]); O[1] = MFMA32(A[3], Vf[0][1], O[1]);
+            O[1] = MFMA32(A[4], Vf[1][0], O[1]); O[1] = MFMA32(A[5], Vf[1][1], O[1]);
+#undef LDF
+#undef FWO
+#undef FQO
+#undef FKO
+#undef FQKO
+            { const int tau0 = 64 * n + 4 * hi;
+#pragma unroll
+              for (int i = 0; i < 2; ++i)
+#pragma unroll
+                for (int r = 0; r < 16; ++r) { const int tau = tau0 + 32 * i + (r & 3) + 8 * (r >> 2); const int trow = d ? Tp - 1 - tau : tau;
+                    __builtin_amdgcn_raw_buffer_store_b16((short)f2bf1(O[i][r]), orsrc, (trow * 1024 + r32) * 2, 0, 0); } }
+            SCAN_BAR();
+        }
+    }
+#undef SC_SRC
 }
 #define KSWZ(row, colB) ((row) * 256 + ((colB) ^ (((row) & 7) << 4)))
 #define SBAR() __builtin_amdgcn_sched_barrier(0)
@@ -706,16 +752,26 @@
 template <int OFF> __device__ __forceinline__ s16x4 tr_read(int vb) {
     s16x4 r; asm volatile("ds_read_b64_tr_b16 %0, %1 offset:%2" : "=&v"(r) : "v"(vb), "i"(OFF) : "memory"); return r;
 }
-template <int D0> __device__ __forceinline__ void pv_one(f32x16& od, int vb, bf16x8 pa0, bf16x8 pa1, bf16x8 pa2, bf16x8 pa3) {
-    const s16x4 l0 = tr_read<v_rd_off(D0, 0, 0)>(vb), h0 = tr_read<v_rd_off(D0, 0, 1)>(vb), l1 = tr_read<v_rd_off(D0, 1, 0)>(vb), h1 = tr_read<v_rd_off(D0, 1, 1)>(vb);
-    const s16x4 l2 = tr_read<v_rd_off(D0, 2, 0)>(vb), h2 = tr_read<v_rd_off(D0, 2, 1)>(vb), l3 = tr_read<v_rd_off(D0, 3, 0)>(vb), h3 = tr_read<v_rd_off(D0, 3, 1)>(vb);
-    asm volatile("s_waitcnt lgkmcnt(0)" ::: "memory"); SBAR();
+struct VFrag { s16x4 l0, h0, l1, h1, l2, h2, l3, h3; };
+template <int D0> __device__ __forceinline__ void vfrag_issue(VFrag& f, int vb) {
+    f.l0 = tr_read<v_rd_off(D0, 0, 0)>(vb); f.h0 = tr_read<v_rd_off(D0, 0, 1)>(vb); f.l1 = tr_read<v_rd_off(D0, 1, 0)>(vb); f.h1 = tr_read<v_rd_off(D0, 1, 1)>(vb);
+    f.l2 = tr_read<v_rd_off(D0, 2, 0)>(vb); f.h2 = tr_read<v_rd_off(D0, 2, 1)>(vb); f.l3 = tr_read<v_rd_off(D0, 3, 0)>(vb); f.h3 = tr_read<v_rd_off(D0, 3, 1)>(vb);
+}
+__device__ __forceinline__ void pv_mma(f32x16& od, const VFrag& f, bf16x8 pa0, bf16x8 pa1, bf16x8 pa2, bf16x8 pa3) {
 #define PK(L, H) (bf16x8){L[0], L[1], L[2], L[3], H[0], H[1], H[2], H[3]}
-    od = MFMA32(pa0, PK(l0, h0), od); od = MFMA32(pa1, PK(l1, h1), od); od = MFMA32(pa2, PK(l2, h2), od); od = MFMA32(pa3, PK(l3, h3), od);
+    od = MFMA32(pa0, PK(f.l0, f.h0), od); od = MFMA32(pa1, PK(f.l1, f.h1), od); od = MFMA32(pa2, PK(f.l2, f.h2), od); od = MFMA32(pa3, PK(f.l3, f.h3), od);
 #undef PK
 }
-__device__ __forceinline__ void pv_d0(f32x16* o, int vb, bf16x8 pa0, bf16x8 pa1, bf16x8 pa2, bf16x8 pa3) {
-    pv_one<0>(o[0], vb, pa0, pa1, pa2, pa3); pv_one<1>(o[1], vb, pa0, pa1, pa2, pa3); pv_one<2>(o[2], vb, pa0, pa1, pa2, pa3); pv_one<3>(o[3], vb, pa0, pa1, pa2, pa3);
+__device__ __forceinline__ void pv_d0(f32x16* o, VFrag& f0, int vb, bf16x8 pa0, bf16x8 pa1, bf16x8 pa2, bf16x8 pa3) {
+    VFrag f1;
+    SBAR(); vfrag_issue<1>(f1, vb);
+    asm volatile("s_waitcnt lgkmcnt(8)" ::: "memory"); SBAR(); pv_mma(o[0], f0, pa0, pa1, pa2, pa3);
+    SBAR(); vfrag_issue<2>(f0, vb);
+    asm volatile("s_waitcnt lgkmcnt(8)" ::: "memory"); SBAR(); pv_mma(o[1], f1, pa0, pa1, pa2, pa3);
+    SBAR(); vfrag_issue<3>(f1, vb);
+    asm volatile("s_waitcnt lgkmcnt(8)" ::: "memory"); SBAR(); pv_mma(o[2], f0, pa0, pa1, pa2, pa3);
+    asm volatile("s_waitcnt lgkmcnt(0)" ::: "memory"); SBAR(); pv_mma(o[3], f1, pa0, pa1, pa2, pa3);
+    SBAR();
 }
 template <bool FIXED>
 __device__ __forceinline__ float softmax_tile(f32x16& p0, f32x16& p1, float& m_reg, float& l_reg, bf16x8& pa0, bf16x8& pa1, bf16x8& pa2, bf16x8& pa3) {
@@ -753,11 +809,16 @@
     return alpha;
 }
 
-struct AttnParams { const float* q_gain; const float* sink; const float* lam; const float* norm_gain; float lambda_init; float bnat; };
+__device__ __forceinline__ int diff_radius(float bnat, int h) {
+    const float slope_n = exp2f(-(float)(h + 1));
+    const float dn = (2.0f * bnat + logf(2.0f / (1.0f - expf(-slope_n))) + 27.73f) / slope_n;
+    return (dn < 1.0e6f) ? (int)dn + 1 : 1000000;
+}
+struct AttnParams { const float* q_gain; const float* sink; const float* lam; const float* norm_gain; float bnat; };
 #define KSWZ64(row, colB) ((row) * 128 + ((colB) ^ ((((row) >> 1) & 7) << 4)))
 
 template <int MODE, bool FIXED>
-__device__ __forceinline__ void attn_unit(LAS unsigned char* lds, unsigned char* ws, const AttnParams& P, int l, int Tp, int sq, int h, int qb, int tid, int wave, int lane) {
+__device__ __forceinline__ void attn_unit(LAS unsigned char* lds, unsigned char* ws, const AttnParams& P, int l, int Tp, int sq, int h, int qb, int part, int np, int pslot, int tid, int wave, int lane) {
     constexpr int NPASS_M = MODE ? 2 : 1, NDD = MODE ? 4 : 8;
     const bf16* PROJ = (const bf16*)(ws + WS_PROJ);
     const int r32 = lane & 31, hi = lane >> 5;
@@ -771,14 +832,14 @@
     if (MODE == 0) { jlo = (q0 - 128) / 64; if (jlo < 0) jlo = 0; const int e = (q0 + 384) / 64; if (e < jhi) jhi = e; }
     else {
         float bn = P.bnat; asm volatile("" : "+v"(bn));
-        const float dn = (2.0f * bn + logf(2.0f / (1.0f - expf(-slope_n))) + 27.73f) / slope_n;
-        const int dk = (dn < 1.0e6f) ? (int)dn + 1 : 1000000;
+        const int dk = diff_radius(bn, h);
         const int a = q0 - dk; jlo = a > 0 ? (a >> 6) : 0; const int e = ((q0 + 255 + dk) >> 6) + 1; if (e < jhi) jhi = e;
+        if (np > 1) { const int len = (jhi - jlo + np - 1) / np; jlo += part * len; const int e2 = jlo + len; if (e2 < jhi) jhi = e2; }
     }
     LAS unsigned char* V_lds = lds + AT_V; LAS unsigned char* K_lds = lds + AT_K;
     LAS float* wsf = (LAS float*)(lds + AT_WS) + wave * 64; LAS float* li_l = wsf; LAS float* al_l = wsf + 32;
     float* park = (float*)(ws + WS_PARK) + ((size_t)(blockIdx.x * NWAVES + wave) * 64 + lane) * 64;
-    const float qpos = (float)(q0 + wave * 32 + r32);
+    const float qposh = (float)(q0 + wave * 32 + r32 - 4 * hi);
     const int vb0 = (int)(uintptr_t)V_lds + v_rd_base(lane);
     const int sr = tid >> 4, sc = (tid & 15) * 8, vst0 = v_st(sr, sc), vst1 = v_st(32 + sr, sc);
     const int kr1 = tid >> 3, kc1 = (tid & 7) * 8;
@@ -794,7 +855,7 @@
                 qf[d0][0] = bflo(w.x); qf[d0][1] = bfhi(w.x); qf[d0][2] = bflo(w.y); qf[d0][3] = bfhi(w.y); qf[d0][4] = bflo(w.z); qf[d0][5] = bfhi(w.z); qf[d0][6] = bflo(w.w); qf[d0][7] = bfhi(w.w);
 #pragma unroll
                 for (int e = 0; e < 8; ++e) ss += qf[d0][e] * qf[d0][e]; }
-            ss += __shfl_xor(ss, 32);
+            ss = half_sum(ss);
             const float rs = MODE ? (1.0f / sqrtf(ss * (1.0f / 64.0f) + NORM_EPS)) * (0.125f * LOG2E) : (1.0f / sqrtf(ss * (1.0f / 128.0f) + NORM_EPS)) * (0.08838834764831845f * LOG2E);
 #pragma unroll
             for (int d0 = 0; d0 < NDD; ++d0) { const float* g = P.q_gain + d0 * 16 + hi * 8;
@@ -810,46 +871,58 @@
             for (int r = 0; r < 16; ++r) o[d][r] = 0.f;
         const bf16* Vg = PROJ + (size_t)seq0 * LDP + vcol + sc;
         const bf16* Kg = MODE ? PROJ + (size_t)(seq0 + kr1) * LDP + kcol + mp * 64 + kc1 : PROJ + (size_t)seq0 * LDP + kcol + sc;
-        v4u vs0, vs1, ks0, ks1;
-#define SLOAD(k0) do { vs0 = *(const v4u*)(Vg + (size_t)((k0) + sr) * LDP); vs1 = *(const v4u*)(Vg + (size_t)((k0) + 32 + sr) * LDP); \
-        if (MODE) { ks0 = *(const v4u*)(Kg + (size_t)(k0) * LDP); } \
-        else { ks0 = *(const v4u*)(Kg + (size_t)((k0) + sr) * LDP); ks1 = *(const v4u*)(Kg + (size_t)((k0) + 32 + sr) * LDP); } } while (0)
-#define SWRITE(b) do { *(LAS v4u*)(V_lds + (b) * 16384 + vst0) = vs0; *(LAS v4u*)(V_lds + (b) * 16384 + vst1) = vs1; \
-        if (MODE) { *(LAS v4u*)(K_lds + (b) * 16384 + KSWZ64(kr1, kc1 * 2)) = ks0; } \
-        else { *(LAS v4u*)(K_lds + (b) * 16384 + KSWZ(sr, sc * 2)) = ks0; *(LAS v4u*)(K_lds + (b) * 16384 + KSWZ(32 + sr, sc * 2)) = ks1; } } while (0)
-        SLOAD(jlo * 64);
+        constexpr int DEPTH = MODE ? 2 : 1;
+        struct Stg { v4u vs0, vs1, ks0, ks1; };
+        Stg sA, sB;
+#define SLOAD(S, k0) do { S.vs0 = *(const v4u*)(Vg + (size_t)((k0) + sr) * LDP); S.vs1 = *(const v4u*)(Vg + (size_t)((k0) + 32 + sr) * LDP); \
+        if (MODE) { S.ks0 = *(const v4u*)(Kg + (size_t)(k0) * LDP); } \
+        else { S.ks0 = *(const v4u*)(Kg + (size_t)((k0) + sr) * LDP); S.ks1 = *(const v4u*)(Kg + (size_t)((k0) + 32 + sr) * LDP); } } while (0)
+#define SWRITE(S, b) do { *(LAS v4u*)(V_lds + (b) * 16384 + vst0) = S.vs0; *(LAS v4u*)(V_lds + (b) * 16384 + vst1) = S.vs1; \
+        if (MODE) { *(LAS v4u*)(K_lds + (b) * 16384 + KSWZ64(kr1, kc1 * 2)) = S.ks0; } \
+        else { *(LAS v4u*)(K_lds + (b) * 16384 + KSWZ(sr, sc * 2)) = S.ks0; *(LAS v4u*)(K_lds + (b) * 16384 + KSWZ(32 + sr, sc * 2)) = S.ks1; } } while (0)
+#define TILE(S, jj) do { const int j_ = (jj); const int b_ = (j_ - jlo) & 1; \
+            SWRITE(S, b_); \
+            if (j_ + DEPTH < jhi) SLOAD(S, (j_ + DEPTH) * 64); \
+            asm volatile("s_waitcnt lgkmcnt(0)" ::: "memory"); __builtin_amdgcn_s_barrier(); asm volatile("" ::: "memory"); \
+            const LAS unsigned char* Kb = K_lds + b_ * 16384; const int vb = vb0 + b_ * 16384; \
+            const float fi = qposh - (float)(j_ * 64);                 \
+            f32x16 p0, p1; \
+            _Pragma("unroll") for (int r = 0; r < 16; ++r) { p0[r] = 0.f; p1[r] = 0.f; } \
+            _Pragma("unroll") for (int dd = 0; dd < NDD; ++dd) { const int cb = (dd * 16 + hi * 8) * 2; \
+                const bf16x8 b0 = MODE ? *(const LAS bf16x8*)(Kb + KSWZ64(r32, cb)) : *(const LAS bf16x8*)(Kb + KSWZ(r32, cb)); \
+                const bf16x8 b1 = MODE ? *(const LAS bf16x8*)(Kb + KSWZ64(32 + r32, cb)) : *(const LAS bf16x8*)(Kb + KSWZ(32 + r32, cb)); \
+                p0 = MFMA32(b0, qr[dd], p0); p1 = MFMA32(b1, qr[dd], p1); } \
+            VFrag vf0; SBAR(); vfrag_issue<0>(vf0, vb); SBAR();                \
+            _Pragma("unroll") for (int r = 0; r < 16; ++r) { const float dd0 = fabsf(fi - (float)((r & 3) + 8 * (r >> 2))), dd1 = fabsf(fi - (float)(32 + (r & 3) + 8 * (r >> 2))); \
+                p0[r] = fmaf(-slope2, dd0, p0[r]); p1[r] = fmaf(-slope2, dd1, p1[r]); \
+                if (MODE == 0) { if (dd0 > 128.f) p0[r] = -INFINITY; if (dd1 > 128.f) p1[r] = -INFINITY; } } \
+            bf16x8 pa0, pa1, pa2, pa3; \
+            const float alpha = softmax_tile<FIXED>(p0, p1, m_reg, l_reg, pa0, pa1, pa2, pa3); \
+            if (!FIXED && __any(alpha < 1.f)) { if (hi == 0) al_l[r32] = alpha; asm volatile("s_waitcnt lgkmcnt(0)" ::: "memory"); \
+                _Pragma("unroll") for (int r = 0; r < 16; ++r) { const float a = al_l[crow(r, hi)]; \
+                    _Pragma("unroll") for (int d = 0; d < 4; ++d) o[d][r] *= a; } } \
+            pv_d0(o, vf0, vb, pa0, pa1, pa2, pa3); } while (0)
+        if (jlo < jhi) SLOAD(sA, jlo * 64);
+        if (DEPTH == 2 && jlo + 1 < jhi) SLOAD(sB, (jlo + 1) * 64);
 #pragma unroll 1
-        for (int j = jlo; j < jhi; ++j) {
-            const int b = (j - jlo) & 1;
-            SWRITE(b);
-            if (j + 1 < jhi) SLOAD((j + 1) * 64);
-            asm volatile("s_waitcnt lgkmcnt(0)" ::: "memory"); __builtin_amdgcn_s_barrier(); asm volatile("" ::: "memory");
-            const LAS unsigned char* Kb = K_lds + b * 16384; const int vb = vb0 + b * 16384;
-            const float fi = qpos - (float)(j * 64);
-            f32x16 p0, p1;
-#pragma unroll
-            for (int r = 0; r < 16; ++r) { p0[r] = 0.f; p1[r] = 0.f; }
-#pragma unroll
-            for (int dd = 0; dd < NDD; ++dd) { const int cb = (dd * 16 + hi * 8) * 2;
-                const bf16x8 b0 = MODE ? *(const LAS bf16x8*)(Kb + KSWZ64(r32, cb)) : *(const LAS bf16x8*)(Kb + KSWZ(r32, cb));
-                const bf16x8 b1 = MODE ? *(const LAS bf16x8*)(Kb + KSWZ64(32 + r32, cb)) : *(const LAS bf16x8*)(Kb + KSWZ(32 + r32, cb));
-                p0 = MFMA32(b0, qr[dd], p0); p1 = MFMA32(b1, qr[dd], p1); }
-#pragma unroll
-            for (int r = 0; r < 16; ++r) { const float dd0 = fabsf(fi - (float)crow(r, hi)), dd1 = fabsf(fi - (float)(32 + crow(r, hi)));
-                p0[r] = fmaf(-slope2, dd0, p0[r]); p1[r] = fmaf(-slope2, dd1, p1[r]);
-                if (MODE == 0) { if (dd0 > 128.f) p0[r] = -INFINITY; if (dd1 > 128.f) p1[r] = -INFINITY; } }
-            bf16x8 pa0, pa1, pa2, pa3;
-            const float alpha = softmax_tile<FIXED>(p0, p1, m_reg, l_reg, pa0, pa1, pa2, pa3);
-            if (!FIXED && __any(alpha < 1.f)) { if (hi == 0) al_l[r32] = alpha; asm volatile("s_waitcnt lgkmcnt(0)" ::: "memory");
-#pragma unroll
-                for (int r = 0; r < 16; ++r) { const float a = al_l[crow(r, hi)];
-#pragma unroll
-                    for (int d = 0; d < 4; ++d) o[d][r] *= a; } }
-            pv_d0(o, vb, pa0, pa1, pa2, pa3);
-        }
+        for (int j = jlo; j < jhi; j += 2) {
+            TILE(sA, j);
+            if (j + 1 < jhi) { if (DEPTH == 2) TILE(sB, j + 1); else TILE(sA, j + 1); }
+        }
+#undef TILE
 #undef SLOAD
 #undef SWRITE
         asm volatile("s_waitcnt lgkmcnt(0)" ::: "memory"); __builtin_amdgcn_s_barrier(); asm volatile("" ::: "memory");
+        if (MODE == 1 && pslot >= 0) {
+            float* po = (float*)(ws + WS_PART) + ((size_t)(pslot * 2 + mp) * 256 + wave * 32 + 4 * hi) * 128 + r32;
+#pragma unroll
+            for (int g = 0; g < 4; ++g) { float* pg = po + g * 8 * 128; asm volatile("" : "+v"(pg));
+#pragma unroll
+                for (int e = 0; e < 4; ++e)
+#pragma unroll
+                    for (int d = 0; d < 4; ++d) pg[e * 128 + d * 32] = o[d][4 * g + e]; }
+            if (hi == 0) ((float*)(ws + WS_PARTL))[(pslot * 2 + mp) * 256 + wave * 32 + r32] = l_reg;
+        } else
         if (MODE == 1 && mp == 0) {
             if (hi == 0) li_l[r32] = l_reg;
             asm volatile("s_waitcnt lgkmcnt(0)" ::: "memory");
@@ -863,7 +936,8 @@
             asm volatile("s_waitcnt lgkmcnt(0)" ::: "memory");
         }
     }
-    float lam = 0.f; float lin = P.lambda_init; asm volatile("" : "+v"(lin));
+    if (MODE == 1 && pslot >= 0) return;
+    float lam = 0.f; int ll_ = l; asm volatile("" : "+s"(ll_)); const float lin = 0.8f - 0.6f * expf(-0.3f * (float)ll_);
     if (MODE == 1) { const float a = P.lam[lane] * P.lam[64 + lane], bq = P.lam[128 + lane] * P.lam[192 + lane]; lam = expf(wave_sum(a)) - expf(wave_sum(bq)) + lin; }
     LAS float* ost = (LAS float*)(lds + AT_OST + wave * AT_OST_W);
     {
@@ -891,7 +965,7 @@
         if (MODE == 1) { float ss = 0.f;
 #pragma unroll
             for (int e = 0; e < 64; ++e) ss += v[e] * v[e];
-            ss += __shfl_xor(ss, 1); rs = (1.0f / sqrtf(ss * (1.0f / 128.0f) + NORM_EPS)) * (1.0f - lin); }
+            ss += xshfl<1>(ss); rs = (1.0f / sqrtf(ss * (1.0f / 128.0f) + NORM_EPS)) * (1.0f - lin); }
         const v4u* zp = (const v4u*)(PROJ + grow * LDP + zcol + half * 64);
         bf16* yb = (bf16*)(ws + WS_Y + (MODE ? 2 : 1) * SZ_Y1) + grow * 1024 + h * 128 + half * 64;
 #pragma unroll
@@ -913,6 +987,10 @@
 #endif
 #define PH4_ON(k) (ONLY_SUB < 0 || ONLY_SUB == (k))
 #define PH_ON(k) (ONLY_PHASE < 0 || ONLY_PHASE == (k))
+#ifndef DUP_PHASE
+#define DUP_PHASE -1
+#endif
+#define NREP(k) ((DUP_PHASE == (k)) ? 2 : 1)
 #ifndef MK_PER_PHASE
 #define MK_PER_PHASE 0
 #endif
@@ -928,13 +1006,30 @@
     const int G = gridDim.x, bx = blockIdx.x, ngw = G * NWAVES;
     unsigned char* ws = args.ws;
     unsigned* ctl = (unsigned*)(ws + WS_CTL);
-    if (tid0 < 64) MISC[tid0] = 0u;
+    if (tid0 < 128) MISC[tid0] = 0u;
     __syncthreads();
     XcdBarrier bar; bar.bar = ctl + CW_BAR; bar.x = 0; bar.st = nullptr;
     if (!MK_PER_PHASE) bar = xcd_barrier_post(ctl + CW_BAR, MISC + 8);
     const int lo = args.ph_lo, hi = args.ph_hi;
 #define IN(k) (lo <= (k) && (k) < hi)
 #define LAUNDER_TID() int tid = tid0; asm volatile("" : "+v"(tid)); const int lane = tid & 63, wave = __builtin_amdgcn_readfirstlane(tid >> 6), gw = bx * NWAVES + wave; (void)lane; (void)gw
+#define TBR(i) __builtin_amdgcn_readfirstlane((int)TB[i])
+#define T_GT 0
+#define T_PB 32
+#define T_NPH 40
+#define T_NDF 48
+#define DIFF_TABLE(bd_, fixd_) volatile LAS int* TB = (volatile LAS int*)(MISC + 16); do { const int per_ = nseq * (Tp / 256); \
+        if (tid0 == 0) { int g = 0, ps = 0; \
+            for (int hh = 7; hh >= 0; --hh) { const int dk = diff_radius((bd_), hh); int ntm = (255 + 2 * dk) / 64 + 2; if (ntm > Tp / 64) ntm = Tp / 64; \
+                int np = (fixd_) ? (ntm + 63) / 64 : 1; if (np > 4) np = 4; if (np > 1 && ps + np * per_ > PART_SLOTS) np = 1; \
+                TB[T_NPH + hh] = np; TB[T_PB + hh] = (np > 1) ? ps : -1; if (np > 1) ps += np * per_; \
+                for (int p = 0; p < np; ++p) TB[T_GT + g++] = hh | (p << 8) | (np << 16); } \
+            TB[T_NDF] = g * per_; } \
+        __syncthreads(); } while (0)
+#define DIFF_BOUND(bd_) float bd_; { int ln_ = tid0; asm volatile("" : "+v"(ln_)); const int ln = ln_ & 63; const float* dqg_ = diff_q_gain + l * 64; const float* dkg_ = diff_k_gain + l * 64; \
+        float gq = fabsf(dqg_[ln]), gk = fabsf(dkg_[ln]); \
+        gq = wave_max(gq); gk = wave_max(gk); \
+        bd_ = 8.0f * gq * gk * 1.02f; }
 #define SEAM(k) do { if (!MK_PER_PHASE && IN(k) && IN((k) + 1)) xcd_barrier(bar); } while (0)
 
     const __attribute__((address_space(4))) unsigned char* kargs = (const __attribute__((address_space(4))) unsigned char*)__builtin_amdgcn_kernarg_segment_ptr();
@@ -969,7 +1064,8 @@
 
         if (PH_ON(1) && IN(pb + 0)) { LAUNDER_TID(); const float* xin = XIN(); const float* ng = norm_gain + l * DM; for (int m = gw; m < PASS_ROWS; m += ngw) rms_row(xin + (size_t)m * DM, ng, HN + (size_t)m * DM, lane); }
         SEAM(pb + 0);
-        if (PH_ON(2) && IN(pb + 1)) {
+        if (PH_ON(2) && IN(pb + 1)) for (int rep = 0; rep < NREP(2); ++rep) {
+            if (rep) xcd_barrier(bar);
             pg8::Gemm g{HN, (const bf16*)(ws + WS_WIN + (size_t)l * SZ_WIN_L), PASS_ROWS, NPROJ, DM}; pg8::StaticOrder S; S.init(PASS_ROWS, NPROJ, G, bx);
             pg8::EpiProj E{PROJ, LDP, C_GATE / 256, C_BA / 256};
             pg8::gemm_phase<pg8::EpiProj, pg8::StaticOrder, true, true>(lds, g, S, E);
@@ -978,39 +1074,44 @@
         if (PH_ON(3) && IN(pb + 2)) {
             LAUNDER_TID();
             { const float* cw = conv_w; const float* al = a_log; const float* db = dt_bias;
-              for (int u = bx; u < 2048; u += G) gdn_prep_unit(lds, ws, cw, al, db, l, Tp, u >> 3, u & 7, tid, wave, lane); }
+              for (int rep = 0; rep < NREP(3); ++rep) for (int u = bx; u < 2048; u += G) gdn_prep_unit(lds, ws, cw, al, db, l, Tp, u >> 3, u & 7, tid, wave, lane); }
             { const float* skg = swa_k_gain + l * 128; const float* dkg = diff_k_gain + l * 64;
               for (int m = gw; m < PASS_ROWS; m += ngw) knorm_row(PROJ + (size_t)m * LDP, skg, dkg, lane); }
         }
         SEAM(pb + 2);
-        if (PH_ON(4) && IN(pb + 3)) {
-            const int nchain = nseq * 16, nqb = Tp / 256, nblk = nseq * 8 * nqb, total = nchain + 2 * nblk;
+        if (PH_ON(4) && IN(pb + 3)) for (int rep = 0; rep < ((DUP_PHASE == 4 || DUP_PHASE == 5 || DUP_PHASE == 8 || DUP_PHASE == 9) ? 2 : 1); ++rep) {
+            if (rep) xcd_barrier(bar);
+            const int nchain = nseq * 16, nqb = Tp / 256, nblk = nseq * 8 * nqb;
             float bd, bs;
             const float* dqg = diff_q_gain + l * 64; const float* sqg = swa_q_gain + l * 128;
             { int ln_ = tid0; asm volatile("" : "+v"(ln_)); const int ln = ln_ & 63; const float* dkg = diff_k_gain + l * 64; const float* skg = swa_k_gain + l * 128;
               float gq = fabsf(dqg[ln]), gk = fabsf(dkg[ln]);
               float sq_ = fmaxf(fabsf(sqg[ln]), fabsf(sqg[64 + ln])), sk_ = fmaxf(fabsf(skg[ln]), fabsf(skg[64 + ln]));
-#pragma unroll
-              for (int o = 1; o < 64; o <<= 1) { gq = fmaxf(gq, __shfl_xor(gq, o)); gk = fmaxf(gk, __shfl_xor(gk, o)); sq_ = fmaxf(sq_, __shfl_xor(sq_, o)); sk_ = fmaxf(sk_, __shfl_xor(sk_, o)); }
+              gq = wave_max(gq); gk = wave_max(gk); sq_ = wave_max(sq_); sk_ = wave_max(sk_);
               bd = 8.0f * gq * gk * 1.02f; bs = 11.3137085f * sq_ * sk_ * 1.02f; }
             const bool fixd = (bd * LOG2E < 60.f) && (bd == bd), fixs = (bs * LOG2E < 60.f) && (bs == bs);
 #define UNIFORM_F(x) __builtin_bit_cast(float, __builtin_amdgcn_readfirstlane(__builtin_bit_cast(int, (float)(x))))
-            AttnParams PD{dqg, nullptr, diff_lambda + l * 256, diff_norm_gain + l * 128, UNIFORM_F(0.8f - 0.6f * expf(-0.3f * (float)l)), UNIFORM_F(bd)};
-            AttnParams PS{sqg, swa_sink + l * 8, nullptr, nullptr, 0.f, UNIFORM_F(bs)};
+            AttnParams PD{dqg, nullptr, diff_lambda + l * 256, diff_norm_gain + l * 128, UNIFORM_F(bd)};
+            AttnParams PS{sqg, swa_sink + l * 8, nullptr, nullptr, UNIFORM_F(bs)};
+            DIFF_TABLE(bd, fixd);
+            const int ndiff = TBR(T_NDF);
+            const int item_lo = (rep == 1 && DUP_PHASE == 8) ? nchain : ((rep == 1 && DUP_PHASE == 9) ? nchain + ndiff : 0);
+            const int total = (rep == 1 && DUP_PHASE == 5) ? nchain : ((rep == 1 && DUP_PHASE == 8) ? nchain + ndiff : nchain + ndiff + nblk);
 #pragma unroll 1
             for (;;) {
                 LAUNDER_TID();
-                if (tid == 0) MISC[0] = __hip_atomic_fetch_add(ctl + CW_QUEUE + it * 64, 1u, __ATOMIC_RELAXED, __HIP_MEMORY_SCOPE_AGENT);
+                if (tid == 0) MISC[0] = __hip_atomic_fetch_add(ctl + CW_QUEUE + it * 64 + rep * 32, 1u, __ATOMIC_RELAXED, __HIP_MEMORY_SCOPE_AGENT);
                 __syncthreads();
-                const int item = (int)MISC[0];
+                const int item = __builtin_amdgcn_readfirstlane((int)MISC[0]) + item_lo;
                 __syncthreads();
                 if (item >= total) break;
                 if (PH4_ON(0) && item < nchain) { gdn_scan_unit(lds, ws, Tp, item >> 4, (item >> 1) & 7, item & 1, tid, wave, lane); }
-                else if (PH4_ON(1) && item < nchain + nblk) { const int u = item - nchain, per = nseq * nqb;
-                    const int hh = 7 - u / per, rr = u % per, sq = rr / nqb, qb = rr % nqb;
-                    if (fixd) attn_unit<1, true>(lds, ws, PD, l, Tp, sq, hh, qb, tid, wave, lane); else attn_unit<1, false>(lds, ws, PD, l, Tp, sq, hh, qb, tid, wave, lane); }
-                else if (PH4_ON(2)) { const int u = item - nchain - nblk;
-                    if (fixs) attn_unit<0, true>(lds, ws, PS, l, Tp, u / (8 * nqb), (u / nqb) & 7, u % nqb, tid, wave, lane); else attn_unit<0, false>(lds, ws, PS, l, Tp, u / (8 * nqb), (u / nqb) & 7, u % nqb, tid, wave, lane); }
+                else if (PH4_ON(1) && item < nchain + ndiff) { const int u = item - nchain, per = nseq * nqb;
+                    const int g = u / per, un = u - g * per, e = TBR(T_GT + g), hh = e & 0xff, part = (e >> 8) & 0xff, np = e >> 16, sq = un / nqb, qb = un - sq * nqb;
+                    const int pslot = (np > 1) ? TBR(T_PB + hh) + un * np + part : -1;
+                    if (fixd) attn_unit<1, true>(lds, ws, PD, l, Tp, sq, hh, qb, part, np, pslot, tid, wave, lane); else attn_unit<1, false>(lds, ws, PD, l, Tp, sq, hh, qb, 0, 1, -1, tid, wave, lane); }
+                else if (PH4_ON(2)) { const int u = item - nchain - ndiff;
+                    if (fixs) attn_unit<0, true>(lds, ws, PS, l, Tp, u / (8 * nqb), (u / nqb) & 7, u % nqb, 0, 1, -1, tid, wave, lane); else attn_unit<0, false>(lds, ws, PS, l, Tp, u / (8 * nqb), (u / nqb) & 7, u % nqb, 0, 1, -1, tid, wave, lane); }
                 __syncthreads();
             }
         }
@@ -1021,22 +1122,33 @@
             const float* gng = gdn_norm_gain + l * 128;
             for (int m = gw; m < PASS_ROWS; m += ngw)
                 gdn_final_row(OD + (size_t)m * 1024, OD + (size_t)(PASS_ROWS + m) * 1024, PROJ + (size_t)m * LDP + C_GZ, gng, (bf16*)(ws + WS_Y) + (size_t)m * 1024, lane);
+            { DIFF_BOUND(bdf); const bool fixf = (bdf * LOG2E < 60.f) && (bdf == bdf);
+              DIFF_TABLE(bdf, fixf);
+              const float* dl = diff_lambda + l * 256; const float* dng = diff_norm_gain + l * 128;
+              const float lin = 0.8f - 0.6f * expf(-0.3f * (float)l);
+              const float lam = expf(wave_sum(dl[lane] * dl[64 + lane])) - expf(wave_sum(dl[128 + lane] * dl[192 + lane])) + lin;
+              const int nqb = Tp / 256;
+              for (int hh = 7; hh >= 0; --hh) { const int np = TBR(T_NPH + hh); if (np <= 1) continue; const int pb0 = TBR(T_PB + hh);
+                  for (int m = gw; m < PASS_ROWS; m += ngw) { const int sq = m / Tp, t = m - sq * Tp, qb = t >> 8, rr = t & 255;
+                      diff_final_row(ws, pb0 + (sq * nqb + qb) * np, np, rr, lam, lin, PROJ + (size_t)m * LDP + C_DZ + hh * 128, dng, (bf16*)(ws + WS_Y + 2 * SZ_Y1) + (size_t)m * 1024 + hh * 128, lane); } } }
         }
         SEAM(pb + 4);
-        if (PH_ON(6) && IN(pb + 5)) {
+        if (PH_ON(6) && IN(pb + 5)) for (int rep = 0; rep < NREP(6); ++rep) {
+            if (rep) xcd_barrier(bar);
             pg8::StaticOrder S; S.init(PASS_ROWS, DM, G, bx);
             unsigned char* wsp = ws;
             if (PH4_ON(0)) { pg8::Gemm g{(const bf16*)(wsp + WS_Y), (const bf16*)(wsp + WS_WBR + (size_t)(l * 3 + 0) * SZ_WBR_1), PASS_ROWS, DM, 1024};
-              pg8::EpiMerge<0> E{(const bf16*)(wsp + WS_PROJ) + C_GATE, LDP, (float*)(wsp + WS_MTMP), DM, (bf16*)(wsp + WS_MRG), DM}; pg8::gemm_phase<pg8::EpiMerge<0>, pg8::StaticOrder, true, true>(lds, g, S, E); }
+              pg8::EpiMerge<0> E{(const bf16*)(wsp + WS_PROJ) + C_GATE, LDP, (bf16*)(wsp + WS_MTMP), DM, (bf16*)(wsp + WS_MRG), DM}; pg8::gemm_phase<pg8::EpiMerge<0>, pg8::StaticOrder, true, true>(lds, g, S, E); }
             asm volatile("" : "+s"(wsp) :: "memory");
             if (PH4_ON(1)) { pg8::Gemm g{(const bf16*)(wsp + WS_Y + SZ_Y1), (const bf16*)(wsp + WS_WBR + (size_t)(l * 3 + 1) * SZ_WBR_1), PASS_ROWS, DM, 1024};
-              pg8::EpiMerge<1> E{(const bf16*)(wsp + WS_PROJ) + C_GATE + DM, LDP, (float*)(wsp + WS_MTMP), DM, (bf16*)(wsp + WS_MRG), DM}; pg8::gemm_phase<pg8::EpiMerge<1>, pg8::StaticOrder, true, true>(lds, g, S, E); }
+              pg8::EpiMerge<1> E{(const bf16*)(wsp + WS_PROJ) + C_GATE + DM, LDP, (bf16*)(wsp + WS_MTMP), DM, (bf16*)(wsp + WS_MRG), DM}; pg8::gemm_phase<pg8::EpiMerge<1>, pg8::StaticOrder, true, true>(lds, g, S, E); }
             asm volatile("" : "+s"(wsp) :: "memory");
             if (PH4_ON(2)) { pg8::Gemm g{(const bf16*)(wsp + WS_Y + 2 * SZ_Y1), (const bf16*)(wsp + WS_WBR + (size_t)(l * 3 + 2) * SZ_WBR_1), PASS_ROWS, DM, 1024};
-              pg8::EpiMerge<2> E{(const bf16*)(wsp + WS_PROJ) + C_GATE + 2 * DM, LDP, (float*)(wsp + WS_MTMP), DM, (bf16*)(wsp + WS_MRG), DM}; pg8::gemm_phase<pg8::EpiMerge<2>, pg8::StaticOrder, true, true>(lds, g, S, E); }
+              pg8::EpiMerge<2> E{(const bf16*)(wsp + WS_PROJ) + C_GATE + 2 * DM, LDP, (bf16*)(wsp + WS_MTMP), DM, (bf16*)(wsp + WS_MRG), DM}; pg8::gemm_phase<pg8::EpiMerge<2>, pg8::StaticOrder, true, true>(lds, g, S, E); }
         }
         SEAM(pb + 5);
-        if (PH_ON(7) && IN(pb + 6)) {
+        if (PH_ON(7) && IN(pb + 6)) for (int rep = 0; rep < ((l == 0) ? NREP(7) : 1); ++rep) {
+            if (rep) xcd_barrier(bar);
             pg8::Gemm g{MRG, (const bf16*)(ws + WS_WOUT + (size_t)l * SZ_WOUT_L), PASS_ROWS, DM, DM}; pg8::StaticOrder S; S.init(PASS_ROWS, DM, G, bx);
             pg8::EpiOut E{XIN(), args.out + (size_t)p * PASS_ROWS * DM, DM};
             pg8::gemm_phase<pg8::EpiOut, pg8::StaticOrder, true, true>(lds, g, S, E);
@@ -1044,6 +1156,13 @@
     }
 #undef IN
 #undef SEAM
+#undef TBR
+#undef T_GT
+#undef T_PB
+#undef T_NPH
+#undef T_NDF
+#undef DIFF_TABLE
+#undef DIFF_BOUND
 #undef XIN
 #undef x_prompt
 #undef x_sample
```
